# Optimization experiments

Hardware: AMD Instinct MI355X
Metric: run time of the kernel (lower is better)

## Reference

```python
"""One inference step of a 2-layer hybrid decoder trunk (interleaved mixers) for a prompt group and a sample group that share weights.

Layer i uses token mixer (i mod 2): even layers use sliding-window grouped-query attention (window 128) with learned per-head attention sinks and ALiBi, computed in banded 128-blocks; odd layers use a Griffin recurrent block (GeLU gate branch, width-4 causal depthwise conv, RG-LRU). Every layer: x += mixer(rmsnorm(x)); x += swiglu(rmsnorm(x)). Final RMSNorm.

Inputs:
  x_prompt   (BATCH, SEQ, D_MODEL)          positions 0..SEQ-1
  x_sample   (DEC_BATCH, DEC_SEQ, D_MODEL)  positions PAST_LEN..PAST_LEN+DEC_SEQ-1
  cache_k, cache_v (N_ATTN_LAYERS, DEC_BATCH, WINDOW, N_KV_HEADS, HEAD_DIM)  K/V of positions PAST_LEN-WINDOW..PAST_LEN-1
  state_conv (N_REC_LAYERS, DEC_BATCH, CONV_WIDTH-1, D_RNN)  last conv input rows
  state_h    (N_REC_LAYERS, DEC_BATCH, D_RNN)                RG-LRU hidden state
  weights (stacked over the layers that use them).
Outputs (tuple):
  y_prompt (BATCH, SEQ, D_MODEL), y_sample (DEC_BATCH, DEC_SEQ, D_MODEL),
  new_k_prompt, new_v_prompt (N_ATTN_LAYERS, BATCH, WINDOW, N_KV_HEADS, HEAD_DIM),
  new_k_sample, new_v_sample (N_ATTN_LAYERS, DEC_BATCH, WINDOW, N_KV_HEADS, HEAD_DIM),
  new_conv_prompt (N_REC_LAYERS, BATCH, CONV_WIDTH-1, D_RNN), new_h_prompt (N_REC_LAYERS, BATCH, D_RNN),
  new_conv_sample (N_REC_LAYERS, DEC_BATCH, CONV_WIDTH-1, D_RNN), new_h_sample (N_REC_LAYERS, DEC_BATCH, D_RNN).
"""
import jax, jax.numpy as jnp
from jax import lax

D_MODEL = 1024
BATCH = 4
SEQ = 8192
DEPTH = 2
DEC_BATCH = 128
DEC_SEQ = 4

N_HEADS = 16
N_KV_HEADS = 4
HEAD_DIM = 64
GROUP = N_HEADS // N_KV_HEADS
WINDOW = 128
BLOCK = WINDOW
D_RNN = D_MODEL
N_LRU_BLOCKS = 4
LRU_BLOCK = D_RNN // N_LRU_BLOCKS
CONV_WIDTH = 4
LRU_C = 8.0
D_FF = -(-8 * D_MODEL // (3 * 256)) * 256
N_ATTN_LAYERS = (DEPTH + 1) // 2
N_REC_LAYERS = DEPTH // 2
EPS = 1e-6
NEG_INF = -1e30


def rms_norm(x, g):
    xf = x.astype(jnp.float32)
    y = xf * lax.rsqrt(jnp.mean(xf * xf, axis=-1, keepdims=True) + EPS)
    return (y * g.astype(jnp.float32)).astype(x.dtype)


def alibi_slopes():
    return 2.0 ** (-8.0 * jnp.arange(1, N_HEADS + 1, dtype=jnp.float32) / N_HEADS)


def qkv_proj(h, w_qkv):
    B, T, _ = h.shape
    qkv = h @ w_qkv
    q = qkv[..., :N_HEADS * HEAD_DIM].reshape(B, T, N_KV_HEADS, GROUP, HEAD_DIM)
    k = qkv[..., N_HEADS * HEAD_DIM:(N_HEADS + N_KV_HEADS) * HEAD_DIM].reshape(B, T, N_KV_HEADS, HEAD_DIM)
    v = qkv[..., (N_HEADS + N_KV_HEADS) * HEAD_DIM:].reshape(B, T, N_KV_HEADS, HEAD_DIM)
    return q, k, v


def sink_attend(q, k, v, dist, valid, sinks):
    s = jnp.einsum('...qkgd,...skd->...kgqs', q, k, preferred_element_type=jnp.float32) * (HEAD_DIM ** -0.5)
    slopes = alibi_slopes().reshape(N_KV_HEADS, GROUP, 1, 1)
    s = jnp.where(valid, s - slopes * dist.astype(jnp.float32), NEG_INF)
    sink = jnp.broadcast_to(sinks.astype(jnp.float32).reshape(N_KV_HEADS, GROUP, 1, 1), s.shape[:-1] + (1,))
    p = jax.nn.softmax(jnp.concatenate([s, sink], axis=-1), axis=-1)[..., :-1]
    return jnp.einsum('...kgqs,...skd->...qkgd', p.astype(v.dtype), v)


def swa_prompt(h, w_qkv, w_o, sinks):
    B, S, _ = h.shape
    nb = S // BLOCK
    q, k, v = qkv_proj(h, w_qkv)
    qb = q.reshape(B, nb, BLOCK, N_KV_HEADS, GROUP, HEAD_DIM)
    kb = k.reshape(B, nb, BLOCK, N_KV_HEADS, HEAD_DIM)
    vb = v.reshape(B, nb, BLOCK, N_KV_HEADS, HEAD_DIM)
    zk = jnp.zeros_like(kb[:, :1])
    kk = jnp.concatenate([jnp.concatenate([zk, kb[:, :-1]], axis=1), kb], axis=2)
    vv = jnp.concatenate([jnp.concatenate([zk, vb[:, :-1]], axis=1), vb], axis=2)
    qi = jnp.arange(BLOCK)[:, None]
    si = jnp.arange(2 * BLOCK)[None, :]
    dist = qi - si + BLOCK
    band = (dist >= 0) & (dist <= WINDOW)
    key_pos = jnp.arange(nb)[:, None, None] * BLOCK - BLOCK + si
    valid = (band[None] & (key_pos >= 0))[:, None, None]
    o = sink_attend(qb, kk, vv, dist, valid, sinks)
    y = o.reshape(B, S, N_HEADS * HEAD_DIM) @ w_o
    return y, k[:, S - WINDOW:], v[:, S - WINDOW:]


def swa_sample(h, cache_k, cache_v, w_qkv, w_o, sinks):
    B, T, _ = h.shape
    q, k, v = qkv_proj(h, w_qkv)
    kk = jnp.concatenate([cache_k.astype(k.dtype), k], axis=1)
    vv = jnp.concatenate([cache_v.astype(v.dtype), v], axis=1)
    qi = jnp.arange(T)[:, None]
    si = jnp.arange(WINDOW + T)[None, :]
    dist = qi - si + WINDOW
    valid = (dist >= 0) & (dist <= WINDOW)
    o = sink_attend(q, kk, vv, dist, valid, sinks)
    y = o.reshape(B, T, N_HEADS * HEAD_DIM) @ w_o
    return y, kk[:, T:], vv[:, T:]


def lru_combine(left, right):
    a1, b1 = left
    a2, b2 = right
    return a1 * a2, a2 * b1 + b2


def recurrent_block(h, conv_state, h0, w_in, conv_w, conv_b, w_rg, b_rg, w_ig, b_ig, lam, w_out):
    B, T, _ = h.shape
    gate, xb = jnp.split(h @ w_in, 2, axis=-1)
    xp = jnp.concatenate([conv_state.astype(xb.dtype), xb], axis=1)
    xc = sum((xp[:, j:j + T] * conv_w[j] for j in range(CONV_WIDTH)), conv_b)
    xr = xc.reshape(B, T, N_LRU_BLOCKS, LRU_BLOCK)
    r = jax.nn.sigmoid(jnp.einsum('btnc,ncd->btnd', xr, w_rg) + b_rg.reshape(N_LRU_BLOCKS, LRU_BLOCK)).reshape(B, T, D_RNN)
    i = jax.nn.sigmoid(jnp.einsum('btnc,ncd->btnd', xr, w_ig) + b_ig.reshape(N_LRU_BLOCKS, LRU_BLOCK)).reshape(B, T, D_RNN)
    log_a = -LRU_C * r.astype(jnp.float32) * jax.nn.softplus(-lam.astype(jnp.float32))
    a = jnp.exp(log_a)
    b = jnp.sqrt(-jnp.expm1(2.0 * log_a)) * (i * xc).astype(jnp.float32)
    b = b.at[:, 0].add(a[:, 0] * h0.astype(jnp.float32))
    _, hs = lax.associative_scan(lru_combine, (a, b), axis=1)
    y = (hs.astype(h.dtype) * jax.nn.gelu(gate)) @ w_out
    return y, xp[:, T:], hs[:, -1]


def swiglu(h, w_in, w_out):
    g, u = jnp.split(h @ w_in, 2, axis=-1)
    return (jax.nn.silu(g) * u) @ w_out


def setup_inputs(seed: int = 0) -> dict:
    key = jax.random.key(seed)
    ks = jax.random.split(key, 24)
    f32 = jnp.float32
    nrm = lambda k, shape, s: jax.random.normal(k, shape, f32) * s
    qkv_w = (N_HEADS + 2 * N_KV_HEADS) * HEAD_DIM
    u = jax.random.uniform(ks[20], (N_REC_LAYERS, D_RNN), f32, minval=0.9, maxval=0.999)
    a_base = u ** (1.0 / LRU_C)
    return {
        "x_prompt": nrm(ks[0], (BATCH, SEQ, D_MODEL), 1.0),
        "x_sample": nrm(ks[1], (DEC_BATCH, DEC_SEQ, D_MODEL), 1.0),
        "cache_k": nrm(ks[2], (N_ATTN_LAYERS, DEC_BATCH, WINDOW, N_KV_HEADS, HEAD_DIM), 1.0),
        "cache_v": nrm(ks[3], (N_ATTN_LAYERS, DEC_BATCH, WINDOW, N_KV_HEADS, HEAD_DIM), 1.0),
        "state_conv": nrm(ks[4], (N_REC_LAYERS, DEC_BATCH, CONV_WIDTH - 1, D_RNN), 1.0),
        "state_h": nrm(ks[5], (N_REC_LAYERS, DEC_BATCH, D_RNN), 0.5),
        "attn_norm": 1.0 + nrm(ks[6], (N_ATTN_LAYERS, D_MODEL), 0.02),
        "w_qkv": nrm(ks[7], (N_ATTN_LAYERS, D_MODEL, qkv_w), D_MODEL ** -0.5),
        "w_attn_out": nrm(ks[8], (N_ATTN_LAYERS, N_HEADS * HEAD_DIM, D_MODEL), (N_HEADS * HEAD_DIM) ** -0.5),
        "attn_sinks": nrm(ks[9], (N_ATTN_LAYERS, N_HEADS), 1.0),
        "rec_norm": 1.0 + nrm(ks[10], (N_REC_LAYERS, D_MODEL), 0.02),
        "w_rec_in": nrm(ks[11], (N_REC_LAYERS, D_MODEL, 2 * D_RNN), D_MODEL ** -0.5),
        "conv_w": nrm(ks[12], (N_REC_LAYERS, CONV_WIDTH, D_RNN), CONV_WIDTH ** -0.5),
        "conv_b": nrm(ks[13], (N_REC_LAYERS, D_RNN), 0.1),
        "w_rgate": nrm(ks[14], (N_REC_LAYERS, N_LRU_BLOCKS, LRU_BLOCK, LRU_BLOCK), LRU_BLOCK ** -0.5),
        "b_rgate": nrm(ks[15], (N_REC_LAYERS, D_RNN), 0.1),
        "w_igate": nrm(ks[16], (N_REC_LAYERS, N_LRU_BLOCKS, LRU_BLOCK, LRU_BLOCK), LRU_BLOCK ** -0.5),
        "b_igate": nrm(ks[17], (N_REC_LAYERS, D_RNN), 0.1),
        "lru_lambda": jnp.log(a_base) - jnp.log1p(-a_base),
        "w_rec_out": nrm(ks[18], (N_REC_LAYERS, D_RNN, D_MODEL), D_RNN ** -0.5),
        "ffn_norm": 1.0 + nrm(ks[19], (DEPTH, D_MODEL), 0.02),
        "w_ffn_in": nrm(ks[21], (DEPTH, D_MODEL, 2 * D_FF), D_MODEL ** -0.5),
        "w_ffn_out": nrm(ks[22], (DEPTH, D_FF, D_MODEL), D_FF ** -0.5),
        "final_norm": 1.0 + nrm(ks[23], (D_MODEL,), 0.02),
    }


def reference(x_prompt, x_sample, cache_k, cache_v, state_conv, state_h, attn_norm, w_qkv, w_attn_out, attn_sinks, rec_norm, w_rec_in, conv_w, conv_b, w_rgate, b_rgate, w_igate, b_igate, lru_lambda, w_rec_out, ffn_norm, w_ffn_in, w_ffn_out, final_norm):
    xp, xs = x_prompt, x_sample
    nk_p, nv_p, nk_s, nv_s = [], [], [], []
    nc_p, nh_p, nc_s, nh_s = [], [], [], []
    for layer in range(DEPTH):
        j = layer // 2
        if layer % 2 == 0:
            yp, kp, vp = swa_prompt(rms_norm(xp, attn_norm[j]), w_qkv[j], w_attn_out[j], attn_sinks[j])
            ys, ks_, vs_ = swa_sample(rms_norm(xs, attn_norm[j]), cache_k[j], cache_v[j], w_qkv[j], w_attn_out[j], attn_sinks[j])
            nk_p.append(kp); nv_p.append(vp); nk_s.append(ks_); nv_s.append(vs_)
        else:
            rec_w = (w_rec_in[j], conv_w[j], conv_b[j], w_rgate[j], b_rgate[j], w_igate[j], b_igate[j], lru_lambda[j], w_rec_out[j])
            zc = jnp.zeros((xp.shape[0], CONV_WIDTH - 1, D_RNN), xp.dtype)
            zh = jnp.zeros((xp.shape[0], D_RNN), jnp.float32)
            yp, cp, hp = recurrent_block(rms_norm(xp, rec_norm[j]), zc, zh, *rec_w)
            ys, cs, hs = recurrent_block(rms_norm(xs, rec_norm[j]), state_conv[j], state_h[j], *rec_w)
            nc_p.append(cp); nh_p.append(hp); nc_s.append(cs); nh_s.append(hs)
        xp = xp + yp
        xs = xs + ys
        xp = xp + swiglu(rms_norm(xp, ffn_norm[layer]), w_ffn_in[layer], w_ffn_out[layer])
        xs = xs + swiglu(rms_norm(xs, ffn_norm[layer]), w_ffn_in[layer], w_ffn_out[layer])
    y_prompt = rms_norm(xp, final_norm)
    y_sample = rms_norm(xs, final_norm)
    return (y_prompt, y_sample, jnp.stack(nk_p), jnp.stack(nv_p), jnp.stack(nk_s), jnp.stack(nv_s), jnp.stack(nc_p), jnp.stack(nh_p), jnp.stack(nc_s), jnp.stack(nh_s))
```

## Files before the change

kernel.hip:

```cpp
#include <hip/hip_runtime.h>
#include <cstdio>
#include <cstdint>
namespace pg8 {
#define PG8_LAS __attribute__((address_space(3)))
typedef unsigned short bf16_t;
typedef short bf16x8 __attribute__((ext_vector_type(8)));
typedef float f32x4 __attribute__((ext_vector_type(4)));
typedef unsigned u32x4 __attribute__((ext_vector_type(4)));
constexpr int BM = 256, BK = 64, HALF = 128, HTB = HALF * BK * 2  , STAGE_BYTES = 8 * HTB, NXCD = 8;

__host__ __device__ __forceinline__ int lds_byte(int r, int c) { const int st = (r >> 4) * 2 + (c >> 5), rr = r & 15, cc = c & 31, ob = rr * 64 + cc * 2; return st * 1024 + (ob ^ (((ob >> 9) & 1) << 5)); }
__host__ __device__ __forceinline__ void stage_rc(int b, int& R, int& C) { const int st = b / 1024, sb = b % 1024, swz = sb ^ (((sb >> 9) & 1) << 5); R = (st >> 1) * 16 + swz / 64; C = (st & 1) * 32 + (swz % 64) / 2; }
__host__ __device__ __forceinline__ int perm32(int rho) { const int n = rho >> 4, i = rho & 15; return 8 * (i >> 2) + 4 * n + (i & 3); }

struct Unit { int pm, pn; };
struct Gemm { const bf16_t* A; const bf16_t* Bt; int K, lda, ldb, acol_shift, acol_bytes;
    __device__ __forceinline__ const char* abase(const Unit& u) const { return (const char*)A + (size_t)u.pm * 512 * lda + (size_t)((u.pn >> acol_shift) * acol_bytes); }
    __device__ __forceinline__ const char* bbase(const Unit& u) const { return (const char*)Bt + (size_t)u.pn * 512 * ldb; } };

struct StaticOrder {
    int nM, nN, nwg, G, c, WGM;
    __host__ __device__ void init(int M, int N, int G_, int c_, int wgm = 16) { nM = M / BM; nN = N / BM; nwg = nM * nN; G = G_; c = c_; WGM = wgm; }
    __host__ __device__ bool next(int i, Unit& u) const {
        const long L = (long)i * G + c; if (L >= nwg) return false;
        int wgid = (int)L; { const int q = nwg / NXCD, r = nwg % NXCD, xcd = wgid % NXCD, off = wgid / NXCD; wgid = (xcd < r ? xcd * (q + 1) : r * (q + 1) + (xcd - r) * q) + off; }
        const int nig = WGM * nN, gid = wgid / nig, fm = gid * WGM, gsz = (nM - fm) < WGM ? (nM - fm) : WGM;
        u.pm = fm + ((wgid % nig) % gsz); u.pn = (wgid % nig) / gsz; return true;
    }
    __device__ __forceinline__ void a_ready(const Unit&) const {}
    __device__ __forceinline__ void done(const Unit&) const {}
};

#ifndef PG_ZEROC
#define PG_ZEROC 1
#endif
template <class Epi, class Sched, bool ALIGN_EPI = false, bool SP2 = false>
__device__ __forceinline__ void gemm_phase(PG8_LAS unsigned char* lds, const int wid, const Gemm g, const Sched& S, const Epi& E) {
    unsigned z_ = 0u; asm volatile("" : "+v"(z_));
    const int lane = (int)__builtin_amdgcn_mbcnt_hi(~0u, __builtin_amdgcn_mbcnt_lo(~0u, z_)), tid = wid * 64 + lane, wr = wid >> 2, wc = wid & 3, fr = lane & 15, fq = lane >> 4;
#if defined(PROBE_K2) && PROBE_K2
    const int K = g.K, ntr = K / BK, nt = 2 * ntr;
#define PG8_KT(t_) ((t_) % ntr)
#else
    const int K = g.K, nt = K / BK;
#define PG8_KT(t_) (t_)
#endif
    unsigned voffA[2], voffB[2];
#pragma unroll
    for (int i = 0; i < 2; ++i) { int R, C; stage_rc(tid * 16 + i * 8192, R, C); const int Rb = Epi::PERM ? ((R & ~31) + perm32(R & 31)) : R;
        voffA[i] = (unsigned)(((R >> 4) * (g.lda >> 5) + (C >> 5)) * 1024 + (R & 15) * 64 + (C & 31) * 2); voffB[i] = (unsigned)(((Rb >> 4) * (g.ldb >> 5) + (C >> 5)) * 1024 + (Rb & 15) * 64 + (C & 31) * 2); }
    const size_t kstep = 2048, kstepB = 2048;
    const size_t hstepA = (size_t)HALF * g.lda * 2, hstepB = (size_t)HALF * g.ldb * 2;

    const unsigned ldsw = (unsigned)wid * 1024u;
    const int aoff = lds_byte(wr * 64 + fr, fq * 8), boff = lds_byte(wc * 32 + fr, fq * 8);
#define PG8_SA(b, h) (((b) * 2 + (h)) * HTB)
#define PG8_SB(b, h) ((4 + (b) * 2 + (h)) * HTB)
#define PG8_STAGE(bufoff, gbase, voff) do { _Pragma("unroll") for (int _i = 0; _i < 2; ++_i) \
        __builtin_amdgcn_global_load_lds((const unsigned*)((const char*)(gbase) + (voff)[_i]), (PG8_LAS unsigned*)(lds + (bufoff) + ldsw + _i * 8192), 16, 0, 0); } while (0)
#define PG8_LDA(dst, b, h) do { _Pragma("unroll") for (int m = 0; m < 4; ++m) _Pragma("unroll") for (int k = 0; k < 2; ++k) dst[m][k] = *(const PG8_LAS bf16x8*)(lds + PG8_SA(b, h) + aoff + m * 2048 + k * 1024); } while (0)
#define PG8_LDB(dst, b, h) do { _Pragma("unroll") for (int n = 0; n < 2; ++n) _Pragma("unroll") for (int k = 0; k < 2; ++k) dst[n][k] = *(const PG8_LAS bf16x8*)(lds + PG8_SB(b, h) + boff + n * 2048 + k * 1024); } while (0)
#define PG8_MMA(ai, bj, At, Bt) do { PG8_PRIO(1); _Pragma("unroll") for (int m = 0; m < 4; ++m) _Pragma("unroll") for (int n = 0; n < 2; ++n) _Pragma("unroll") for (int k = 0; k < 2; ++k) \
        { acc[ai][bj][m][n] = __builtin_amdgcn_mfma_f32_16x16x32_bf16(Bt[n][k], At[m][k], acc[ai][bj][m][n], 0, 0, 0); PG8_MMA_AGAIN(ai, bj, m, n, k, At, Bt) } PG8_PRIO(0); } while (0)
#define PG8_MMAZ(ai, bj, At, Bt) do { PG8_PRIO(1); _Pragma("unroll") for (int m = 0; m < 4; ++m) _Pragma("unroll") for (int n = 0; n < 2; ++n) \
        { asm("v_mfma_f32_16x16x32_bf16 %0, %1, %2, 0" : "=&v"(acc[ai][bj][m][n]) : "v"(Bt[n][0]), "v"(At[m][0])); \
          acc[ai][bj][m][n] = __builtin_amdgcn_mfma_f32_16x16x32_bf16(Bt[n][1], At[m][1], acc[ai][bj][m][n], 0, 0, 0); } PG8_PRIO(0); } while (0)
#if defined(PROBE_MMA2) && PROBE_MMA2
#define PG8_MMA_AGAIN(ai, bj, m, n, k, At, Bt) acc[ai][bj][m][n] = __builtin_amdgcn_mfma_f32_16x16x32_bf16(Bt[n][k], At[m][k], acc[ai][bj][m][n], 0, 0, 0);
#else
#define PG8_MMA_AGAIN(ai, bj, m, n, k, At, Bt)
#endif
#if defined(PG_STATIC_PRIO) && PG_STATIC_PRIO
#define PG8_PRIO(x)
#else
#define PG8_PRIO(x) __builtin_amdgcn_s_setprio(x)
#endif
#define PG8_WAIT_V(n) asm volatile("s_waitcnt vmcnt(" #n ")" ::: "memory")
#define PG8_WAIT_L(n) asm volatile("s_waitcnt lgkmcnt(" #n ")" ::: "memory")
#define PG8_BAR __builtin_amdgcn_s_barrier()
#define PG8_SCHED __builtin_amdgcn_sched_barrier(0)
#define PG8_SP2SEQ(PG8_MA_, PG8_MB_) \
            PG8_LDB(B0, 0, 0); PG8_LDB(B1, 0, 1); PG8_SCHED; PG8_LDA(At, 0, 0); PG8_STAGE(PG8_SA(1, 1), a1 + hstepA, voffA); \
            PG8_WAIT_V(8); PG8_WAIT_L(0); PG8_BAR; PG8_MA_(0, 0, At, B0); PG8_MA_(0, 1, At, B1); PG8_BAR; PG8_SCHED; \
            PG8_LDA(At, 0, 1); PG8_STAGE(PG8_SB(0, 0), b2, voffB); PG8_STAGE(PG8_SB(0, 1), b2 + hstepB, voffB); PG8_STAGE(PG8_SA(0, 0), a2, voffA); \
            PG8_WAIT_V(8); PG8_WAIT_L(0); PG8_BAR; PG8_MA_(1, 0, At, B0); PG8_MA_(1, 1, At, B1); PG8_BAR; PG8_SCHED; \
            PG8_LDB(B0, 1, 0); PG8_LDB(B1, 1, 1); PG8_SCHED; PG8_LDA(At, 1, 0); PG8_STAGE(PG8_SA(0, 1), a2 + hstepA, voffA); \
            PG8_WAIT_V(8); PG8_WAIT_L(0); PG8_BAR; PG8_MB_(0, 0, At, B0); PG8_MB_(0, 1, At, B1); PG8_BAR; PG8_SCHED; \
            PG8_LDA(At, 1, 1); PG8_STAGE(PG8_SB(1, 0), b3, voffB); PG8_STAGE(PG8_SB(1, 1), b3 + hstepB, voffB); PG8_STAGE(PG8_SA(1, 0), a3, voffA); \
            PG8_WAIT_V(8); PG8_WAIT_L(0); PG8_BAR; PG8_MB_(1, 0, At, B0); PG8_MB_(1, 1, At, B1); PG8_BAR; PG8_SCHED;
    Unit cur, nxt; int ui = 0;
    if (!S.next(0, cur)) return;
#if defined(PG_STATIC_PRIO) && PG_STATIC_PRIO
    if (wr == (PG_STATIC_PRIO - 1)) __builtin_amdgcn_s_setprio(1);
#endif
    f32x4 acc[2][2][4][2];
    if constexpr (!SP2 || !PG_ZEROC) {
#pragma unroll
    for (int a = 0; a < 2; ++a)
#pragma unroll
        for (int b = 0; b < 2; ++b)
#pragma unroll
            for (int m = 0; m < 4; ++m)
#pragma unroll
                for (int n = 0; n < 2; ++n) acc[a][b][m][n] = (f32x4){0.f, 0.f, 0.f, 0.f};
    }
    bf16x8 At[4][2], B0[2][2], B1[2][2];
    const char* cA = g.abase(cur); const char* cB = g.bbase(cur);
    S.a_ready(cur);
    E.first_unit(cur, wid);
    if constexpr (SP2) {
        PG8_STAGE(PG8_SB(0, 0), cB, voffB); PG8_STAGE(PG8_SB(0, 1), cB + hstepB, voffB); PG8_STAGE(PG8_SA(0, 0), cA, voffA); PG8_STAGE(PG8_SA(0, 1), cA + hstepA, voffA);
        if (wr == 1) PG8_BAR;
        PG8_WAIT_V(2); PG8_BAR;
        PG8_STAGE(PG8_SB(1, 0), cB + kstepB, voffB); PG8_STAGE(PG8_SA(1, 0), cA + kstep, voffA); PG8_STAGE(PG8_SB(1, 1), cB + hstepB + kstepB, voffB);
        PG8_WAIT_V(6); PG8_BAR;
    } else {
        PG8_STAGE(PG8_SB(0, 0), cB, voffB); PG8_STAGE(PG8_SA(0, 0), cA, voffA); PG8_STAGE(PG8_SB(0, 1), cB + hstepB, voffB); PG8_STAGE(PG8_SA(0, 1), cA + hstepA, voffA);
        if (wr == 1) PG8_BAR;
        PG8_WAIT_V(4); PG8_BAR;
        PG8_STAGE(PG8_SB(1, 0), cB + kstepB, voffB); PG8_STAGE(PG8_SA(1, 0), cA + kstep, voffA); PG8_STAGE(PG8_SB(1, 1), cB + hstepB + kstepB, voffB);
        PG8_WAIT_V(6); PG8_BAR;
    }
    for (;;) {
        const bool has_next = S.next(ui + 1, nxt);
        const char* nA = has_next ? g.abase(nxt) : cA; const char* nB = has_next ? g.bbase(nxt) : cB;
#define PG8_PRE(t) \
            const bool last = ((t) == nt - 2); \
            const char* a1 = cA + (size_t)PG8_KT((t) + 1) * kstep;                                             \
            const char* a2 = last ? nA : cA + (size_t)PG8_KT((t) + 2) * kstep; const char* b2 = last ? nB : cB + (size_t)PG8_KT((t) + 2) * kstepB;     \
            const char* a3 = a2 + kstep; const char* b3 = b2 + kstepB;                                \
            if (last && has_next) S.a_ready(nxt);
        if constexpr (SP2 && PG_ZEROC) { PG8_PRE(0) PG8_SP2SEQ(PG8_MMAZ, PG8_MMA) }
        for (int t = (SP2 && PG_ZEROC) ? 2 : 0; t < nt; t += 2) {
            PG8_PRE(t)
            if constexpr (SP2) {
                PG8_SP2SEQ(PG8_MMA, PG8_MMA)
            } else {
            PG8_LDB(B0, 0, 0); PG8_SCHED; PG8_LDA(At, 0, 0); PG8_STAGE(PG8_SA(1, 1), a1 + hstepA, voffA);
            PG8_WAIT_L(8); PG8_BAR; PG8_WAIT_L(0); PG8_MMA(0, 0, At, B0); PG8_BAR; PG8_SCHED;
            PG8_LDB(B1, 0, 1); PG8_STAGE(PG8_SB(0, 0), b2, voffB);
            PG8_BAR; PG8_WAIT_L(0); PG8_MMA(0, 1, At, B1); PG8_BAR;
            PG8_LDA(At, 0, 1); PG8_STAGE(PG8_SA(0, 0), a2, voffA);
            PG8_BAR; PG8_WAIT_L(0); PG8_MMA(1, 0, At, B0); PG8_BAR; PG8_SCHED;
            PG8_STAGE(PG8_SB(0, 1), b2 + hstepB, voffB);
            PG8_WAIT_V(6); PG8_BAR; PG8_MMA(1, 1, At, B1); PG8_BAR;
            PG8_LDB(B0, 1, 0); PG8_SCHED; PG8_LDA(At, 1, 0); PG8_STAGE(PG8_SA(0, 1), a2 + hstepA, voffA);
            PG8_WAIT_L(8); PG8_BAR; PG8_WAIT_L(0); PG8_MMA(0, 0, At, B0); PG8_BAR; PG8_SCHED;
            PG8_LDB(B1, 1, 1); PG8_STAGE(PG8_SB(1, 0), b3, voffB);
            PG8_BAR; PG8_WAIT_L(0); PG8_MMA(0, 1, At, B1); PG8_BAR;
            PG8_LDA(At, 1, 1); PG8_STAGE(PG8_SA(1, 0), a3, voffA);
            PG8_BAR; PG8_WAIT_L(0); PG8_MMA(1, 0, At, B0); PG8_BAR; PG8_SCHED;
            PG8_STAGE(PG8_SB(1, 1), b3 + hstepB, voffB);
            PG8_WAIT_V(6); PG8_BAR; PG8_MMA(1, 1, At, B1); PG8_BAR;
            }
        }
        if constexpr (ALIGN_EPI) { if (wr == 0) PG8_BAR; }
        if constexpr (!Epi::AFTER_DRAIN) { E(acc, cur, nxt, has_next, ui, wr, wc, fr, fq);
#if defined(PROBE_EPI2) && PROBE_EPI2
            if constexpr (Epi::IDEMP) E(acc, cur, nxt, has_next, ui, wr, wc, fr, fq);
#endif
            S.done(cur); }
        if (!has_next) break;
        if constexpr (!SP2 || !PG_ZEROC) {
#pragma unroll
        for (int a = 0; a < 2; ++a)
#pragma unroll
            for (int b = 0; b < 2; ++b)
#pragma unroll
                for (int m = 0; m < 4; ++m)
#pragma unroll
                    for (int n = 0; n < 2; ++n) acc[a][b][m][n] = (f32x4){0.f, 0.f, 0.f, 0.f};
        }
        cur = nxt; cA = nA; cB = nB; ++ui;
        if constexpr (ALIGN_EPI) { if (wr == 1) PG8_BAR; }
    }
#if defined(PG_STATIC_PRIO) && PG_STATIC_PRIO
    __builtin_amdgcn_s_setprio(0);
#endif
    PG8_WAIT_V(0);
    if constexpr (!ALIGN_EPI) { if (wr == 0) PG8_BAR; }
    PG8_BAR;
    if constexpr (Epi::AFTER_DRAIN) { E.fused(acc, cur, wr, wc, fr, fq, lds, wid, lane); S.done(cur); }
#undef PG8_KT
#undef PG8_SA
#undef PG8_SB
#undef PG8_STAGE
#undef PG8_LDA
#undef PG8_LDB
#undef PG8_MMA
#undef PG8_MMAZ
#undef PG8_PRE
#undef PG8_SP2SEQ
#undef PG8_PRIO
#undef PG8_WAIT_V
#undef PG8_WAIT_L
#undef PG8_BAR
#undef PG8_SCHED
}
}

constexpr int D = 1024, BATCH = 4, SEQ = 8192, DECB = 128, DECT = 4;
constexpr int MP = BATCH * SEQ, MS = DECB * DECT, M = MP + MS;
constexpr int NH = 16, NKV = 4, HD = 64, DFF = 2816, NQKV = 1536;
constexpr float EPS = 1e-6f, LOG2E = 1.4426950408889634f, C2 = 0.125f * LOG2E;
constexpr size_t OFF_Y = 0, OFF_NK_P = 34078720, OFF_NV_P = 34209792, OFF_NK_S = 34340864, OFF_NV_S = 38535168,
                 OFF_NC_P = 42729472, OFF_NH_P = 42741760, OFF_NC_S = 42745856, OFF_NH_S = 43139072;
constexpr size_t MiB = 1u << 20;
constexpr size_t WS_CTL = 0, CTL_ZERO_BYTES = 32768;
constexpr size_t WS_WQKV = 2 * MiB, WS_WO = 5 * MiB, WS_WFI0 = 7 * MiB, WS_WFO0 = 18 * MiB, WS_WRI = 24 * MiB, WS_WG = 28 * MiB, WS_WRO = 29 * MiB, WS_WFI1 = 31 * MiB, WS_WFO1 = 42 * MiB;
constexpr size_t WS_SSS = 48 * MiB + (size_t)33280 * 32;
constexpr size_t WS_SS = 48 * MiB;
constexpr size_t WS_SLA = 51 * MiB, WS_HT = 52 * MiB;
constexpr size_t WS_XB = 56 * MiB;
constexpr size_t WS_R = 128 * MiB;
constexpr size_t WS_Q = WS_R, WS_K = WS_R + 65 * MiB, WS_V = WS_R + 82 * MiB, WS_O = WS_R + 99 * MiB;
constexpr size_t WS_H = WS_R;
constexpr size_t WS_GG = WS_R, WS_XBC = WS_R + 65 * MiB, WS_XC = WS_R + 130 * MiB, WS_LA = WS_R + 195 * MiB, WS_BB = WS_R + 260 * MiB;
constexpr size_t WS_SUBS = WS_R + 326 * MiB, WS_SUBH = WS_R + 330 * MiB;
constexpr size_t WS_END = WS_R + 334 * MiB;
static_assert(WS_END <= 512 * MiB, "ws map");
constexpr int CW_TMO = 0, CW_BAR = 4096;
constexpr int RING_BYTES = 131072, LDSCTL_OFF = RING_BYTES, MISC_OFF = LDSCTL_OFF + 320, LDS_BYTES = 147456;
constexpr int NWAVES = 8;
#ifndef WGM_FI
#define WGM_FI 8
#endif
#ifndef WGM_FO
#define WGM_FO 8
#endif
#ifndef WGM_OT
#define WGM_OT 16
#endif
#define WGM_OF(N_, K_) ((N_) == 2 * DFF ? WGM_FI : ((K_) == DFF ? WGM_FO : WGM_OT))

#define GAS __attribute__((address_space(1)))
#define LAS __attribute__((address_space(3)))
typedef unsigned short bf16;
typedef unsigned v4u __attribute__((ext_vector_type(4)));
typedef unsigned v2u __attribute__((ext_vector_type(2)));
typedef float f32x4 __attribute__((ext_vector_type(4)));
typedef float f32x2 __attribute__((ext_vector_type(2)));
typedef float f32x16 __attribute__((ext_vector_type(16)));
typedef short bf16x8 __attribute__((ext_vector_type(8)));
typedef short s16x4 __attribute__((ext_vector_type(4)));
typedef _Float16 h16x2 __attribute__((ext_vector_type(2)));
typedef _Float16 h16x8 __attribute__((ext_vector_type(8)));
typedef GAS unsigned gu32;
#define RLX_AGENT __ATOMIC_RELAXED, __HIP_MEMORY_SCOPE_AGENT
#define LDS_WAIT() asm volatile("s_waitcnt lgkmcnt(0)" ::: "memory")
#define VM_WAIT() asm volatile("s_waitcnt vmcnt(0)" ::: "memory")
__device__ __forceinline__ unsigned f2bf(float f) { unsigned u = __builtin_bit_cast(unsigned, f); return (u + 0x7fffu + ((u >> 16) & 1u)) >> 16; }
typedef float f32x2_t_ __attribute__((ext_vector_type(2))); typedef __bf16 bf16x2_t_ __attribute__((ext_vector_type(2)));
__device__ __forceinline__ unsigned pk2(float lo, float hi) { f32x2_t_ v = {lo, hi}; bf16x2_t_ b = __builtin_convertvector(v, bf16x2_t_); return __builtin_bit_cast(unsigned, b); }
__device__ __forceinline__ v4u pack8(f32x4 a, f32x4 b) { v4u w; w.x = pk2(a[0], a[1]); w.y = pk2(a[2], a[3]); w.z = pk2(b[0], b[1]); w.w = pk2(b[2], b[3]); return w; }
__device__ __forceinline__ float bf2f(unsigned short b) { return __builtin_bit_cast(float, (unsigned)b << 16); }
__device__ __forceinline__ float bflo(unsigned w) { return __builtin_bit_cast(float, w << 16); }
__device__ __forceinline__ float bfhi(unsigned w) { return __builtin_bit_cast(float, w & 0xffff0000u); }
__device__ __forceinline__ float ex2(float x) { return __builtin_amdgcn_exp2f(x); }
__device__ __forceinline__ float rcpf_(float x) { return __builtin_amdgcn_rcpf(x); }
__device__ __forceinline__ float wave_sum(float v) {
#pragma unroll
    for (int o = 1; o < 64; o <<= 1) v += __shfl_xor(v, o);
    return v;
}
__device__ __forceinline__ float wave_max(float v) {
#pragma unroll
    for (int o = 1; o < 64; o <<= 1) v = fmaxf(v, __shfl_xor(v, o));
    return v;
}

__device__ __forceinline__ unsigned blk_off(int row, int col, int kdim) { return ((unsigned)(row >> 4) * (unsigned)(kdim >> 5) + (unsigned)(col >> 5)) * 512u + (unsigned)((row & 15) * 32 + (col & 31)); }
__device__ __forceinline__ int xb_lane_id() { unsigned z = 0u; asm volatile("" : "+v"(z)); return (int)__builtin_amdgcn_mbcnt_hi(~0u, __builtin_amdgcn_mbcnt_lo(~0u, z)); }
#define XB_T0(b) ((b).wave == 0 && xb_lane_id() == 0)
#define XB_TMO      128
#define XB_XCNT(j)  (256  + 64 * (j))
#define XB_XSUB(j)  (1280 + 64 * (j))
#define XB_XGEN(j)  (2304 + 64 * (j))
#define XB_TOP      3328
#define XB_TOPGEN   3392
#define XCD_BAR_WORDS 3456
#define XB_SPIN_CAP (1u << 18)

__device__ __forceinline__ unsigned xb_ld(unsigned* p)              { return __hip_atomic_load(p, __ATOMIC_RELAXED, __HIP_MEMORY_SCOPE_AGENT); }
__device__ __forceinline__ unsigned xb_add(unsigned* p, unsigned v) { return __hip_atomic_fetch_add(p, v, __ATOMIC_RELAXED, __HIP_MEMORY_SCOPE_AGENT); }
__device__ __forceinline__ unsigned xb_xcc_id() { return (unsigned)__builtin_amdgcn_s_getreg((3 << 11) | 20) & 0xFu; }
#define XB_SPIN(cond, bar) do { unsigned _sp = 0; while (cond) { __builtin_amdgcn_s_sleep(1); \
    if ((++_sp & 255u) == 0u) { if (xb_ld(&(bar)[XB_TMO])) break; if (_sp > XB_SPIN_CAP) { atomicAdd(&(bar)[XB_TMO], 1u); break; } } } } while (0)

struct XcdBarrier {
    unsigned* bar; unsigned x; unsigned G; int wave;
    volatile LAS unsigned* st;
};

__device__ __forceinline__ XcdBarrier xcd_barrier_post(unsigned* bar, volatile LAS unsigned* st, int wave, unsigned G) {
    XcdBarrier b; b.bar = bar; b.x = xb_xcc_id(); b.st = st; b.G = G; b.wave = wave;
    if (XB_T0(b)) (void)xb_add(&bar[XB_XCNT(b.x)], 1u);
    return b;
}
__device__ __forceinline__ void xcd_barrier_complete(unsigned* bar, unsigned x, const unsigned G, unsigned& nloc, unsigned& nx) {
    unsigned sum, cnt, mine, sp = 0u;
    for (;;) {
        sum = 0u; cnt = 0u; mine = 0u;
#pragma unroll
        for (unsigned j = 0; j < 16; ++j) { const unsigned c = xb_ld(&bar[XB_XCNT(j)]); sum += c; cnt += (c > 0u) ? 1u : 0u; mine = (j == x) ? c : mine; }
        if (sum == G) break;
        __builtin_amdgcn_s_sleep(1);
        if ((++sp & 255u) == 0u) { if (xb_ld(&bar[XB_TMO])) break; if (sp > XB_SPIN_CAP) { atomicAdd(&bar[XB_TMO], 1u); break; } }
    }
    nloc = mine > 0u ? mine : 1u; nx = cnt > 0u ? cnt : 1u;
}

__device__ __forceinline__ void xcd_barrier(const XcdBarrier& b) {
    asm volatile("s_waitcnt vmcnt(0)" ::: "memory");
    __syncthreads();
    if (XB_T0(b)) {
        unsigned* bar = b.bar;
        __builtin_amdgcn_s_waitcnt(0);
        unsigned nloc = b.st[0], nx = b.st[1];
        if (nloc == 0u) { xcd_barrier_complete(bar, b.x, b.G, nloc, nx); b.st[0] = nloc; b.st[1] = nx; }
        const unsigned old = xb_add(&bar[XB_XSUB(b.x)], 1u);
        const unsigned gen = old / nloc;
        if (old + 1u == (gen + 1u) * nloc) {
            __builtin_amdgcn_fence(__ATOMIC_RELEASE, "agent");
            asm volatile("s_waitcnt vmcnt(0)" ::: "memory");
            const unsigned og = xb_add(&bar[XB_TOP], 1u);
            const unsigned tg = og / nx;
            if (og + 1u == (tg + 1u) * nx) xb_add(&bar[XB_TOPGEN], 1u);
            else XB_SPIN(xb_ld(&bar[XB_TOPGEN]) == tg, bar);
            __builtin_amdgcn_fence(__ATOMIC_ACQUIRE, "agent");
            xb_add(&bar[XB_XGEN(b.x)], 1u);
            asm volatile("s_waitcnt vmcnt(0)" ::: "memory");
        } else {
            XB_SPIN(xb_ld(&bar[XB_XGEN(b.x)]) == gen, bar);
            __builtin_amdgcn_fence(__ATOMIC_ACQUIRE, "agent");
            asm volatile("s_waitcnt vmcnt(0)" ::: "memory");
        }
    }
    __syncthreads();
}

typedef __attribute__((address_space(4))) const unsigned char* kptr_t;
template <class T> __device__ __forceinline__ T karg(int byte_off) { return *(const __attribute__((address_space(4))) T*)((kptr_t)__builtin_amdgcn_kernarg_segment_ptr() + byte_off); }
#define KIN(k) karg<const float*>(8 * (k))
#define KOUT() karg<float*>(192)
#define KWS() karg<unsigned char*>(200)
__device__ __forceinline__ int lane_id_opaque() { unsigned z = 0u; asm volatile("" : "+v"(z)); return (int)__builtin_amdgcn_mbcnt_hi(~0u, __builtin_amdgcn_mbcnt_lo(~0u, z)); }
struct Frame {
    LAS unsigned char* lds;
    volatile LAS unsigned* MISC;
    int wave, vcu, G, dry;
};

__device__ __forceinline__ int rowmap(int mode, int moff, int n) {
    if (mode == 0) return n + moff;
    if (mode == 1) return n < DFF ? 256 * (n >> 7) + (n & 127) : 256 * ((n - DFF) >> 7) + 128 + ((n - DFF) & 127);
    return moff + 256 * (n >> 7) + (n & 127);
}
__device__ __forceinline__ void tr_item(const float* W, int ldw, int N, const float* gain, bf16* WT, int ldt, int mode, int moff, LAS float* scr, int item, int lane) {
    const int nblk = N / 32, kb = item / nblk, nb = item % nblk, k0 = 64 * kb, n0 = 32 * nb;
    f32x4 v[8]; float gn[8];
#pragma unroll
    for (int i = 0; i < 8; ++i) { const int kk = 8 * i + (lane >> 3); v[i] = *(const f32x4*)(W + (size_t)(k0 + kk) * ldw + n0 + 4 * (lane & 7)); gn[i] = gain ? gain[k0 + kk] : 1.0f; }
#pragma unroll
    for (int i = 0; i < 8; ++i) { const int kk = 8 * i + (lane >> 3); LAS float* d = scr + kk * 33 + 4 * (lane & 7); d[0] = v[i].x * gn[i]; d[1] = v[i].y * gn[i]; d[2] = v[i].z * gn[i]; d[3] = v[i].w * gn[i]; }
    LDS_WAIT(); asm volatile("" ::: "memory");
    const int c = lane & 7;
#pragma unroll
    for (int j = 0; j < 4; ++j) { const int n = (lane >> 3) + 8 * j; const LAS float* s = scr + (8 * c) * 33 + n;
        v4u o; o.x = pk2(s[0 * 33], s[1 * 33]); o.y = pk2(s[2 * 33], s[3 * 33]); o.z = pk2(s[4 * 33], s[5 * 33]); o.w = pk2(s[6 * 33], s[7 * 33]);
        const int wr_ = rowmap(mode, moff, n0 + n), wk_ = k0 + 8 * c;
        *(GAS v4u*)(WT + ((size_t)(wr_ >> 4) * (ldt >> 5) + (wk_ >> 5)) * 512 + (wr_ & 15) * 32 + (wk_ & 31)) = o; }
    LDS_WAIT(); asm volatile("" ::: "memory");
}
__device__ __forceinline__ void p0_prologue(Frame& F) {
    LAS float* scr = (LAS float*)(F.lds + F.wave * 16384);
    const int lane = lane_id_opaque();
    const int gw = F.vcu * NWAVES + F.wave, NGW = F.G * NWAVES;
    constexpr int I_QKV = 16 * 48, I_O = 16 * 32, I_FI = 16 * 176, I_FO = 44 * 32, I_RI = 16 * 64, I_G = 4 * 8, I_RO = 16 * 32;
    constexpr int NITEMS = I_QKV + I_O + 2 * I_FI + 2 * I_FO + I_RI + 8 * I_G + I_RO;
    unsigned char* ws = KWS();
    for (int it = gw; it < NITEMS; it += NGW) {
        int r = it;
        if (r < I_QKV) { tr_item(KIN(7), NQKV, NQKV, KIN(6), (bf16*)(ws + WS_WQKV), D, 0, 0, scr, r, lane); continue; } r -= I_QKV;
        if (r < I_O) { tr_item(KIN(8), D, D, nullptr, (bf16*)(ws + WS_WO), D, 0, 0, scr, r, lane); continue; } r -= I_O;
        if (r < I_FI) { tr_item(KIN(21), 2 * DFF, 2 * DFF, KIN(20), (bf16*)(ws + WS_WFI0), D, 1, 0, scr, r, lane); continue; } r -= I_FI;
        if (r < I_FI) { tr_item(KIN(21) + (size_t)D * 2 * DFF, 2 * DFF, 2 * DFF, KIN(20) + D, (bf16*)(ws + WS_WFI1), D, 1, 0, scr, r, lane); continue; } r -= I_FI;
        if (r < I_FO) { tr_item(KIN(22), D, D, nullptr, (bf16*)(ws + WS_WFO0), DFF, 0, 0, scr, r, lane); continue; } r -= I_FO;
        if (r < I_FO) { tr_item(KIN(22) + (size_t)DFF * D, D, D, nullptr, (bf16*)(ws + WS_WFO1), DFF, 0, 0, scr, r, lane); continue; } r -= I_FO;
        if (r < I_RI) { tr_item(KIN(11), 2048, 2048, KIN(10), (bf16*)(ws + WS_WRI), D, 0, 0, scr, r, lane); continue; } r -= I_RI;
        if (r < 8 * I_G) { const int q = r / I_G, blk = q >> 1, ig = q & 1;
            tr_item((ig ? KIN(16) : KIN(14)) + (size_t)blk * 65536, 256, 256, nullptr, (bf16*)(ws + WS_WG), 256, 2, 512 * blk + 128 * ig, scr, r % I_G, lane); continue; } r -= 8 * I_G;
        tr_item(KIN(19), D, D, nullptr, (bf16*)(ws + WS_WRO), D, 0, 0, scr, r, lane);
    }
    bf16* XB = (bf16*)(ws + WS_XB); float* SS = (float*)(ws + WS_SS);
    for (int m0 = 2 * gw; m0 < M; m0 += 2 * NGW) {
        const int m1 = m0 + 1;
        const float* xrow0 = m0 < MP ? KIN(0) + (size_t)m0 * D : KIN(1) + (size_t)(m0 - MP) * D;
        const float* xrow1 = m1 < MP ? KIN(0) + (size_t)m1 * D : KIN(1) + (size_t)(m1 - MP) * D;
        f32x4 v[2][2], w[2][2]; float s0 = 0.f, s1 = 0.f;
#pragma unroll
        for (int j = 0; j < 2; ++j) { const int col = 8 * lane + 512 * j;
            v[j][0] = *(const GAS f32x4*)(xrow0 + col); v[j][1] = *(const GAS f32x4*)(xrow0 + col + 4); w[j][0] = *(const GAS f32x4*)(xrow1 + col); w[j][1] = *(const GAS f32x4*)(xrow1 + col + 4); }
#pragma unroll
        for (int j = 0; j < 2; ++j)
#pragma unroll
            for (int n = 0; n < 2; ++n) { s0 += (v[j][n].x * v[j][n].x + v[j][n].y * v[j][n].y) + (v[j][n].z * v[j][n].z + v[j][n].w * v[j][n].w);
                s1 += (w[j][n].x * w[j][n].x + w[j][n].y * w[j][n].y) + (w[j][n].z * w[j][n].z + w[j][n].w * w[j][n].w); }
        s0 = wave_sum(s0); s1 = wave_sum(s1);
#pragma unroll
        for (int j = 0; j < 2; ++j) { const int col = 8 * lane + 512 * j;
            *(GAS v4u*)(XB + blk_off(m0, col, D)) = pack8(v[j][0], v[j][1]); *(GAS v4u*)(XB + blk_off(m1, col, D)) = pack8(w[j][0], w[j][1]); }
        if (m0 < MP) {
            if (lane < 2) *(GAS f32x4*)(SS + (size_t)m0 * 8 + 4 * lane) = (f32x4){lane == 0 ? s0 : 0.f, 0.f, 0.f, 0.f};
            else if (lane < 4) *(GAS f32x4*)(SS + (size_t)m1 * 8 + 4 * (lane - 2)) = (f32x4){lane == 2 ? s1 : 0.f, 0.f, 0.f, 0.f};
        } else if (lane < 8) {
            *(GAS f32x4*)((float*)(ws + WS_SSS) + (size_t)(m0 - MP) * 16 + 4 * lane) = (f32x4){lane == 0 ? s0 : (lane == 4 ? s1 : 0.f), 0.f, 0.f, 0.f}; }
    }
    {
        const int gt = gw * 64 + lane, NGT = NGW * 64; constexpr int PER_B = 31744 / 4;
        constexpr int TOT = 2 * DECB * PER_B;
        for (int i0 = gt; i0 < TOT; i0 += 4 * NGT) {
            f32x4 val[4]; float* dst[4];
#pragma unroll
            for (int q = 0; q < 4; ++q) { const int i = i0 + q * NGT; const int ic = i < TOT ? i : i0;
                const int which = ic / (DECB * PER_B), r = ic % (DECB * PER_B), b = r / PER_B, e = r % PER_B;
                const float* src = (which ? KIN(3) : KIN(2)) + (size_t)b * 32768 + 1024 + (size_t)e * 4;
                dst[q] = KOUT() + (which ? OFF_NV_S : OFF_NK_S) + (size_t)b * 32768 + (size_t)e * 4;
                val[q] = *(const GAS f32x4*)src; }
#pragma unroll
            for (int q = 0; q < 4; ++q) if (i0 + q * NGT < TOT) *(GAS f32x4*)dst[q] = val[q];
        }
    }
}

using pg8::Unit;
__device__ __forceinline__ float msq_of(f32x4 a, f32x4 b) { const f32x2 s = ((f32x2){a.x, a.y} + (f32x2){a.z, a.w}) + ((f32x2){b.x, b.y} + (f32x2){b.z, b.w}); return (s.x + s.y) * (1.0f / D) + EPS; }
__device__ __forceinline__ float rstd_of(f32x4 a, f32x4 b) { return __builtin_amdgcn_rsqf(msq_of(a, b)); }
#ifndef ST_BUF
#define ST_BUF 0
#endif
#if ST_BUF
typedef __amdgpu_buffer_rsrc_t rsrc_t;
__device__ __forceinline__ rsrc_t ws_rsrc(unsigned char* ws) { return __builtin_amdgcn_make_buffer_rsrc(ws, 0, 0x20000000, 0x00020000); }
__device__ __forceinline__ void st16_wt(rsrc_t r, size_t byte_off, v4u v) { __builtin_amdgcn_raw_buffer_store_b128(v, r, (int)byte_off, 0, 0); }
#else
typedef unsigned char* rsrc_t;
__device__ __forceinline__ rsrc_t ws_rsrc(unsigned char* ws) { return ws; }
__device__ __forceinline__ void st16_wt(rsrc_t r, size_t byte_off, v4u v) { *(v4u*)(r + byte_off) = v; }
#endif
struct NoPre {};
struct OpQKV { static constexpr bool CUSTOM = false, PAIRED = false, NEEDS_RSTD = true, HAS_SS = false, WANTS_MSQ = false; typedef NoPre Pre;
    rsrc_t R; const float* SS; float* out;
    __device__ __forceinline__ void init() { unsigned char* ws = KWS(); out = KOUT(); R = ws_rsrc(ws); SS = (const float*)(ws + WS_SS); }
    __device__ __forceinline__ void prep(int, int) {}
    __device__ __forceinline__ Pre preload(int, int, int) const { return Pre{}; }
    __device__ __forceinline__ float apply(int row, int pn, int c, float rs, f32x4 v0, f32x4 v1, const Pre&) const {
        v0 = v0 * rs; v1 = v1 * rs;
        if (pn < 4) { v0 = v0 * C2; v1 = v1 * C2; st16_wt(R, WS_Q + blk_off(row, pn * 256 + c, D) * 2, pack8(v0, v1)); }
        else { st16_wt(R, (pn == 4 ? WS_K : WS_V) + blk_off(row, c, 256) * 2, pack8(v0, v1));
            float* o = nullptr;
            if (row < MP) { const int t = row & (SEQ - 1); if (t >= SEQ - 128) o = out + (pn == 4 ? OFF_NK_P : OFF_NV_P) + (size_t)((row >> 13) * 128 + t - (SEQ - 128)) * 256 + c; }
            else { const int rr = row - MP; o = out + (pn == 4 ? OFF_NK_S : OFF_NV_S) + (size_t)((rr >> 2) * 128 + 124 + (rr & 3)) * 256 + c; }
            if (o) { *(f32x4*)o = v0; *(f32x4*)(o + 4) = v1; } }
        return 0.f; }
};
struct OpRes { static constexpr bool CUSTOM = false, PAIRED = false, NEEDS_RSTD = false, HAS_SS = true, WANTS_MSQ = false; struct Pre { v4u w; };
    bf16* XB; float* SS; rsrc_t R;
    __device__ __forceinline__ void init() { unsigned char* ws = KWS(); XB = (bf16*)(ws + WS_XB); SS = (float*)(ws + WS_SS); R = ws_rsrc(ws); }
    __device__ __forceinline__ void prep(int, int) {}
    __device__ __forceinline__ Pre preload(int row, int pn, int c) const { Pre p; p.w = *(const v4u*)(XB + blk_off(row, pn * 256 + c, D)); return p; }
    __device__ __forceinline__ float apply(int row, int pn, int c, float, f32x4 v0, f32x4 v1, const Pre& p) const {
        const v4u w = p.w;
        v0[0] += bflo(w.x); v0[1] += bfhi(w.x); v0[2] += bflo(w.y); v0[3] += bfhi(w.y); v1[0] += bflo(w.z); v1[1] += bfhi(w.z); v1[2] += bflo(w.w); v1[3] += bfhi(w.w);
        st16_wt(R, WS_XB + blk_off(row, pn * 256 + c, D) * 2, pack8(v0, v1));
        const f32x4 sq = v0 * v0 + v1 * v1; return (sq[0] + sq[1]) + (sq[2] + sq[3]); }
};
struct OpSwiglu { static constexpr bool CUSTOM = false, PAIRED = true, NEEDS_RSTD = true, HAS_SS = false, WANTS_MSQ = true; typedef NoPre Pre;
    rsrc_t R; const float* SS;
    __device__ __forceinline__ void init() { unsigned char* ws = KWS(); R = ws_rsrc(ws); SS = (const float*)(ws + WS_SS); }
    __device__ __forceinline__ void prep(int, int) {}
    __device__ __forceinline__ Pre preload(int, int, int) const { return Pre{}; }
    __device__ __forceinline__ void apply2(int row, int pn, int c, float msq, f32x4 g0, f32x4 g1, f32x4 u0, f32x4 u1, const Pre&) const {
        const float c1 = -LOG2E * __builtin_amdgcn_rsqf(msq);
        const f32x4 x0 = g0 * c1, x1 = g1 * c1;
        const f32x4 e0 = {ex2(x0[0]), ex2(x0[1]), ex2(x0[2]), ex2(x0[3])}, e1 = {ex2(x1[0]), ex2(x1[1]), ex2(x1[2]), ex2(x1[3])};
        const f32x4 d0 = e0 * msq + msq, d1 = e1 * msq + msq;
        const f32x4 q0 = {rcpf_(d0[0]), rcpf_(d0[1]), rcpf_(d0[2]), rcpf_(d0[3])}, q1 = {rcpf_(d1[0]), rcpf_(d1[1]), rcpf_(d1[2]), rcpf_(d1[3])};
        const f32x4 h0 = (g0 * u0) * q0, h1 = (g1 * u1) * q1;
        st16_wt(R, WS_H + blk_off(row, pn * 128 + c, DFF) * 2, pack8(h0, h1));
#if defined(PROBE_ST2) && PROBE_ST2
        st16_wt(R, WS_LA + blk_off(row & 16383, pn * 128 + c, DFF) * 2, pack8(h1, h0));
#endif
    }
};
template <int K> __device__ __forceinline__ float dpp_hist(float cur, float prev) {
    const int o = __builtin_amdgcn_update_dpp(0, __builtin_bit_cast(int, prev), 0x120 + K, 0xf, 0xf, true);
    const int r = __builtin_amdgcn_update_dpp(o, __builtin_bit_cast(int, cur), 0x110 + K, 0xf, 0xf, false);
    return __builtin_bit_cast(float, r); }
__device__ __forceinline__ f32x4 gelu_tanh4(f32x4 g) { constexpr float K0 = -2.0f * LOG2E * 0.7978845608028654f, K1 = K0 * 0.044715f;
    const f32x4 t = (g * g) * K1 + K0, z = t * g; const f32x4 d = (f32x4){ex2(z[0]), ex2(z[1]), ex2(z[2]), ex2(z[3])} + 1.0f;
    return g * (f32x4){rcpf_(d[0]), rcpf_(d[1]), rcpf_(d[2]), rcpf_(d[3])}; }
__device__ __forceinline__ float gelu_tanh_f(float g) { const float z = 0.7978845608028654f * (g + 0.044715f * g * g * g); return g * rcpf_(1.0f + ex2(-2.0f * LOG2E * z)); }
struct OpRecIn { static constexpr bool CUSTOM = true, PAIRED = false, NEEDS_RSTD = true, HAS_SS = false, WANTS_MSQ = false; typedef NoPre Pre;
    rsrc_t R; unsigned char* W; const float* SS; float* out;
    __device__ __forceinline__ void init() { unsigned char* ws = KWS(); out = KOUT(); R = ws_rsrc(ws); W = ws; SS = (const float*)(ws + WS_SS); }
    __device__ __forceinline__ void prep(int, int) {}
    __device__ __forceinline__ Pre preload(int, int, int) const { return Pre{}; }
    __device__ __forceinline__ float apply(int, int, int, float, f32x4, f32x4, const Pre&) const { return 0.f; }
    __device__ __forceinline__ void custom(const f32x4 (&acc)[2][2][4][2], const Unit& u, int wr, int wc, int fr, int fq, const float (&rsv)[2][4]) const {
        const int pn = u.pn, c0 = wc * 32 + 8 * fq;
        if (pn < 4) {
#pragma unroll
            for (int ai = 0; ai < 2; ++ai)
#pragma unroll
                for (int m = 0; m < 4; ++m) { const int row = u.pm * 256 + ai * 128 + wr * 64 + m * 16 + fr; const float rs = rsv[ai][m];
#pragma unroll
                    for (int bj = 0; bj < 2; ++bj) { f32x4 v0 = acc[ai][bj][m][0] * rs, v1 = acc[ai][bj][m][1] * rs;
                        v0 = gelu_tanh4(v0); v1 = gelu_tanh4(v1);
                        st16_wt(R, WS_GG + blk_off(row, pn * 256 + bj * 128 + c0, D) * 2, pack8(v0, v1)); } }
        } else {
            const float* cwp = KIN(12); const float* cbp = KIN(13);
#pragma unroll
            for (int bj = 0; bj < 2; ++bj)
#pragma unroll
              for (int n = 0; n < 2; ++n) { const int col = (pn - 4) * 256 + bj * 128 + c0 + 4 * n;
                asm volatile("" ::: "memory");
                const f32x4 cb = *(const f32x4*)(cbp + col), w0 = *(const f32x4*)(cwp + col), w1 = *(const f32x4*)(cwp + D + col), w2 = *(const f32x4*)(cwp + 2 * D + col), w3 = *(const f32x4*)(cwp + 3 * D + col);
#pragma unroll
                for (int ai = 0; ai < 2; ++ai) { f32x4 prev = (f32x4){0.f, 0.f, 0.f, 0.f};
#pragma unroll
                    for (int m = 0; m < 4; ++m) { const int row = u.pm * 256 + ai * 128 + wr * 64 + m * 16 + fr;
                        const f32x4 cur = acc[ai][bj][m][n] * rsv[ai][m]; f32x4 h1, h2, h3;
#pragma unroll
                        for (int e = 0; e < 4; ++e) { h1[e] = dpp_hist<1>(cur[e], prev[e]); h2[e] = dpp_hist<2>(cur[e], prev[e]); h3[e] = dpp_hist<3>(cur[e], prev[e]); }
                        const f32x4 xc = cb + w3 * cur + w2 * h1 + w1 * h2 + w0 * h3; prev = cur;
                        if (m > 0 || fr >= 3) { v2u w; w.x = pk2(xc[0], xc[1]); w.y = pk2(xc[2], xc[3]); *(v2u*)(W + WS_XC + blk_off(row, col, D) * 2) = w; }
                        if ((m == 0 && fr < 3) || (m == 3 && fr >= 13)) { v2u w; w.x = pk2(cur[0], cur[1]); w.y = pk2(cur[2], cur[3]); *(v2u*)(W + WS_XBC + ((size_t)row * D + col) * 2) = w; }
                        const int t = row & (SEQ - 1);
                        if (t >= SEQ - 3) *(f32x4*)(out + OFF_NC_P + (size_t)((row >> 13) * 3 + t - (SEQ - 3)) * D + col) = cur;
                        asm volatile("" ::: "memory"); } } }
        }
    }
    __device__ __forceinline__ void custom_sk(int row, int r, int uc, int pn, int c, f32x4 v0, f32x4 v1, LAS float* T0, float rs) const {
        v0 = v0 * rs; v1 = v1 * rs;
        if (pn < 4) {
            v0 = gelu_tanh4(v0); v1 = gelu_tanh4(v1);
            st16_wt(R, WS_GG + blk_off(row, pn * 256 + c, D) * 2, pack8(v0, v1));
        } else { *(LAS f32x4*)(T0 + r * 132 + uc) = v0; *(LAS f32x4*)(T0 + r * 132 + uc + 4) = v1; }
        __syncthreads();
        if (pn >= 4) { const int rr = row - MP, t = rr & 3, bsm = rr >> 2, col = (pn - 4) * 256 + c;
            const float* cwp = KIN(12); const float* cbp = KIN(13); const float* cs = KIN(4);
            f32x4 x0 = *(const f32x4*)(cbp + col), x1 = *(const f32x4*)(cbp + col + 4);
            x0 = x0 + *(const f32x4*)(cwp + 3 * D + col) * v0; x1 = x1 + *(const f32x4*)(cwp + 3 * D + col + 4) * v1;
#pragma unroll
            for (int k = 1; k <= 3; ++k) { f32x4 h0, h1;
                if (t >= k) { h0 = *(const LAS f32x4*)(T0 + (r - k) * 132 + uc); h1 = *(const LAS f32x4*)(T0 + (r - k) * 132 + uc + 4); }
                else { const float* p = cs + ((size_t)bsm * 3 + (t + 3 - k)) * D + col; h0 = *(const f32x4*)p; h1 = *(const f32x4*)(p + 4); }
                x0 = x0 + *(const f32x4*)(cwp + (3 - k) * D + col) * h0; x1 = x1 + *(const f32x4*)(cwp + (3 - k) * D + col + 4) * h1; }
            st16_wt(R, WS_XC + blk_off(row, col, D) * 2, pack8(x0, x1));
            if (t >= 1) { float* o = out + OFF_NC_S + (size_t)(bsm * 3 + t - 1) * D + col; *(f32x4*)o = v0; *(f32x4*)(o + 4) = v1; } }
    }
};
struct OpGates { static constexpr bool CUSTOM = false, PAIRED = true, NEEDS_RSTD = false, HAS_SS = false, WANTS_MSQ = false; struct Pre { v4u w; };
    const bf16* XC; rsrc_t R; const float* SS; f32x4 brL[2], biL[2], c8[2];
    __device__ __forceinline__ void init() { unsigned char* ws = KWS(); XC = (const bf16*)(ws + WS_XC); R = ws_rsrc(ws); SS = nullptr; }
    __device__ __forceinline__ void prep(int pn, int c) { const int d0 = (pn >> 1) * 256 + (pn & 1) * 128 + c; const float* brg = KIN(15); const float* big = KIN(17); const float* lam = KIN(18);
#pragma unroll
        for (int e = 0; e < 8; ++e) { brL[e >> 2][e & 3] = LOG2E * brg[d0 + e]; biL[e >> 2][e & 3] = LOG2E * big[d0 + e]; const float ee = ex2(-lam[d0 + e] * LOG2E);
            const float sp = ee > 0.03f ? __logf(1.0f + ee) : ee * (1.0f + ee * (-0.5f + ee * (0.33333334f - 0.25f * ee))); c8[e >> 2][e & 3] = -8.0f * LOG2E * sp; } }
    __device__ __forceinline__ Pre preload(int row, int pn, int c) const { Pre p; p.w = *(const v4u*)(XC + blk_off(row, (pn >> 1) * 256 + (pn & 1) * 128 + c, D)); return p; }
    __device__ __forceinline__ void apply2(int row, int pn, int c, float, f32x4 r0, f32x4 r1, f32x4 i0, f32x4 i1, const Pre& p) const {
        const int d0 = (pn >> 1) * 256 + (pn & 1) * 128 + c;
        const v4u xw = p.w;
        const f32x4 xc[2] = {(f32x4){bflo(xw.x), bfhi(xw.x), bflo(xw.y), bfhi(xw.y)}, (f32x4){bflo(xw.z), bfhi(xw.z), bflo(xw.w), bfhi(xw.w)}};
        h16x8 la8, bb8;
#pragma unroll
        for (int hh = 0; hh < 2; ++hh) {
            const f32x4 tr = (hh ? r1 : r0) * LOG2E + brL[hh], ti = (hh ? i1 : i0) * LOG2E + biL[hh];
            const f32x4 er = (f32x4){ex2(-tr[0]), ex2(-tr[1]), ex2(-tr[2]), ex2(-tr[3])} + 1.0f, ei = (f32x4){ex2(-ti[0]), ex2(-ti[1]), ex2(-ti[2]), ex2(-ti[3])} + 1.0f;
            const f32x4 r = {rcpf_(er[0]), rcpf_(er[1]), rcpf_(er[2]), rcpf_(er[3])}, ig = {rcpf_(ei[0]), rcpf_(ei[1]), rcpf_(ei[2]), rcpf_(ei[3])};
            const f32x4 la2 = r * c8[hh];
            const f32x4 b = ig * xc[hh];
#pragma unroll
            for (int e = 0; e < 4; ++e) { la8[4 * hh + e] = (_Float16)la2[e]; bb8[4 * hh + e] = (_Float16)b[e]; } }
        st16_wt(R, WS_LA + blk_off(row, d0, D) * 2, __builtin_bit_cast(v4u, la8)); st16_wt(R, WS_BB + blk_off(row, d0, D) * 2, __builtin_bit_cast(v4u, bb8)); }
};
constexpr int RSB_OFF = LDSCTL_OFF + 1024 + 4096;
constexpr int RED_OFF = LDSCTL_OFF + 1024;
template <class Op> struct Epi8 { static constexpr bool PERM = true, AFTER_DRAIN = false, IDEMP = !Op::HAS_SS;
    LAS unsigned char* lds;
    __device__ __forceinline__ void first_unit(const Unit& u, int wid) const {
        if constexpr (Op::NEEDS_RSTD) { const int t = wid * 64 + lane_id_opaque();
            if (t < 256) { const float* sp = (const float*)(KWS() + WS_SS) + (unsigned)(u.pm * 256 + t) * 8u; ((LAS float*)(lds + RSB_OFF))[t] = msq_of(*(const f32x4*)sp, *(const f32x4*)(sp + 4)); } } }
    __device__ __forceinline__ void operator()(const f32x4 (&acc_in)[2][2][4][2], const Unit& u, const Unit& nu, bool has_next, int ui, int wr, int wc, int, int) const {
        const int lane_ = lane_id_opaque(), fr = lane_ & 15, fq = lane_ >> 4;
        Op op; op.init();
        const int pn = u.pn, c0 = wc * 32 + 8 * fq;
        op.prep(pn, c0);
#if (defined(PROBE_K2) && PROBE_K2) || (defined(PROBE_MMA2) && PROBE_MMA2)
        f32x4 acc[2][2][4][2];
#pragma unroll
        for (int a_ = 0; a_ < 2; ++a_)
#pragma unroll
            for (int b_ = 0; b_ < 2; ++b_)
#pragma unroll
                for (int m_ = 0; m_ < 4; ++m_)
#pragma unroll
                    for (int n_ = 0; n_ < 2; ++n_) acc[a_][b_][m_][n_] = acc_in[a_][b_][m_][n_] * 0.5f;
#else
        const f32x4 (&acc)[2][2][4][2] = acc_in;
#endif
        LAS float* red = (LAS float*)(lds + RED_OFF);
        f32x4 nsa = (f32x4){0.f, 0.f, 0.f, 0.f}, nsb = nsa;
        const int tq_ = (wr * 4 + wc) * 64 + lane_; const bool nprep_ = Op::NEEDS_RSTD && has_next && tq_ < 256;
        if constexpr (Op::NEEDS_RSTD) { if (nprep_) { const float* sp_ = op.SS + (unsigned)(nu.pm * 256 + tq_) * 8u; nsa = *(const f32x4*)sp_; nsb = *(const f32x4*)(sp_ + 4); } }
        float msv[2][4];
        if constexpr (Op::NEEDS_RSTD) { const LAS float* rsb_ = (const LAS float*)(lds + RSB_OFF) + (ui & 1) * 256 + wr * 64 + fr;
#pragma unroll
            for (int ai = 0; ai < 2; ++ai)
#pragma unroll
                for (int m = 0; m < 4; ++m) msv[ai][m] = rsb_[ai * 128 + m * 16]; }
        if constexpr (Op::CUSTOM) { float rsv[2][4];
#pragma unroll
            for (int ai = 0; ai < 2; ++ai)
#pragma unroll
                for (int m = 0; m < 4; ++m) rsv[ai][m] = __builtin_amdgcn_rsqf(msv[ai][m]);
            asm volatile("" ::: "memory");
            op.custom(acc, u, wr, wc, fr, fq, rsv);
            if (nprep_) ((LAS float*)(lds + RSB_OFF))[((ui + 1) & 1) * 256 + tq_] = msq_of(nsa, nsb);
            return; }
        typename Op::Pre pa[2][4], pb[2][4];
#pragma unroll
        for (int ai = 0; ai < 2; ++ai)
#pragma unroll
            for (int m = 0; m < 4; ++m) { const int row = u.pm * 256 + ai * 128 + wr * 64 + m * 16 + fr;
                pa[ai][m] = op.preload(row, pn, c0); if constexpr (!Op::PAIRED) pb[ai][m] = op.preload(row, pn, 128 + c0); }
#pragma unroll
        for (int ai = 0; ai < 2; ++ai) {
#pragma unroll
            for (int m = 0; m < 4; ++m) { const int rl = ai * 128 + wr * 64 + m * 16 + fr, row = u.pm * 256 + rl;
                float rs = 1.0f; if constexpr (Op::NEEDS_RSTD) rs = Op::WANTS_MSQ ? msv[ai][m] : __builtin_amdgcn_rsqf(msv[ai][m]);
                if constexpr (Op::PAIRED) op.apply2(row, pn, c0, rs, acc[ai][0][m][0], acc[ai][0][m][1], acc[ai][1][m][0], acc[ai][1][m][1], pa[ai][m]);
                else { float ssq = op.apply(row, pn, c0, rs, acc[ai][0][m][0], acc[ai][0][m][1], pa[ai][m]) + op.apply(row, pn, 128 + c0, rs, acc[ai][1][m][0], acc[ai][1][m][1], pb[ai][m]);
                    if constexpr (Op::HAS_SS) { ssq += __shfl_xor(ssq, 16); ssq += __shfl_xor(ssq, 32); if (fq == 0) red[rl * 4 + wc] = ssq; } } }
            asm volatile("" ::: "memory");
        }
        if constexpr (Op::NEEDS_RSTD) { if (nprep_) ((LAS float*)(lds + RSB_OFF))[((ui + 1) & 1) * 256 + tq_] = msq_of(nsa, nsb); }
        if constexpr (Op::HAS_SS) {
            asm volatile("s_waitcnt lgkmcnt(0)" ::: "memory"); __builtin_amdgcn_s_barrier(); asm volatile("" ::: "memory");
            const int t = (wr * 4 + wc) * 64 + lane_;
            if (t < 256) { const f32x4 r = *(const LAS f32x4*)(red + t * 4); *(f32x2*)(op.SS + (size_t)(u.pm * 256 + t) * 8 + 2 * pn) = (f32x2){r.x + r.y, r.z + r.w}; }
        }
    }
};
#ifndef PROBE_SK_RES
#define PROBE_SK_RES 0
#endif
#define SK_LOAD(fa, fb, bi) do { _Pragma("unroll") for (int i_ = 0; i_ < 4; ++i_) { fa[i_] = *(const bf16x8*)(ap + ((bi) * 2 + (i_ >> 1)) * 512 + 16 * (i_ & 1)); \
        fb[i_][0] = *(const bf16x8*)(bp + ((bi) * 2 + (i_ >> 1)) * 512 + 16 * (i_ & 1)); fb[i_][1] = *(const bf16x8*)(bp + (size_t)ldb * 32 + ((bi) * 2 + (i_ >> 1)) * 512 + 16 * (i_ & 1)); } } while (0)
#define SK_MMA(fa, fb) do { _Pragma("unroll") for (int i_ = 0; i_ < 4; ++i_) { acc0 = __builtin_amdgcn_mfma_f32_32x32x16_bf16(fa[i_], fb[i_][0], acc0, 0, 0, 0); acc1 = __builtin_amdgcn_mfma_f32_32x32x16_bf16(fa[i_], fb[i_][1], acc1, 0, 0, 0); } } while (0)
template <class Op, bool C64> __device__ __forceinline__ void skinny_phase(Frame& F, const bf16* A, int lda, int acol_shift, int acol_elems, const bf16* Bt, int ldb, int K, int npn, int kbeg, int kend) {
    static_assert(!C64 || (!Op::PAIRED && !Op::CUSTOM), "64-column units: plain ops only");
    static_assert(!Op::HAS_SS || C64, "row statistics of the sample rows: 16 slots, all rewritten by the 64-column units of a residual GEMM");
    constexpr int NS = C64 ? 8 : 4, TW = C64 ? 68 : 132, SK_T = 32 * TW, USH = C64 ? 6 : 5, JM = C64 ? 3 : 1;
    const int lane = lane_id_opaque(), wid = F.wave, tid = wid * 64 + lane;
    LAS float* T = (LAS float*)F.lds;
    const int kh = C64 ? wid : (wid & 3), cg = C64 ? 0 : (wid >> 2), r32 = lane & 31, hi = lane >> 5;
    const int nbt = K >> 6, nbase = nbt / NS, nrem = nbt - nbase * NS;
    const int nb = nbase + (kh < nrem ? 1 : 0), kst = (kh * nbase + (kh < nrem ? kh : nrem)) * 64;
    bf16x8 a0[4], b0[4][2], a1[4], b1[4][2], a2[4], b2[4][2];
    const bf16* ap = A; const bf16* bp = Bt;
#define SK_SETUP(uu) do { const int pn_ = (uu) >> USH, j_ = ((uu) >> 4) & JM, rb_ = (uu) & 15; \
        { const int m_ = MP + 32 * rb_ + r32; ap = A + ((size_t)(m_ >> 4) * (lda >> 5) + (((pn_ >> acol_shift) * acol_elems + kst) >> 5)) * 512 + (m_ & 15) * 32 + 8 * hi; } \
        { const int n_ = pn_ * 256 + (C64 ? 64 * j_ : (cg == 0 ? 64 * j_ : 128 + 64 * j_)) + r32; bp = Bt + ((size_t)(n_ >> 4) * (ldb >> 5) + (kst >> 5)) * 512 + (n_ & 15) * 32 + 8 * hi; } } while (0)
    if (kbeg >= kend) return;
    { SK_SETUP(F.vcu + kbeg * F.G); SK_LOAD(a0, b0, 0); if (nb > 1) SK_LOAD(a1, b1, 1); }
    const int uend = F.vcu + kend * F.G;
    for (int u = F.vcu + kbeg * F.G; u < uend; u += F.G) {
        const int pn = u >> USH, j = (u >> 4) & JM, rb = u & 15;
        Op op; op.init();
        const bool eact_ = !C64 || tid < 256;
        const int er_ = C64 ? ((tid >> 3) & 31) : (tid >> 4), egrp_ = C64 ? (tid & 7) : (tid & 15), erow_ = MP + 32 * rb + er_;
        const int ec_ = C64 ? 64 * j + 8 * egrp_ : (Op::PAIRED ? 64 * j + 8 * (egrp_ & 7) : (egrp_ < 8 ? 64 * j + 8 * egrp_ : 128 + 64 * j + 8 * egrp_ - 64));
        f32x4 ess0_ = (f32x4){0.f, 0.f, 0.f, 0.f}, ess1_ = ess0_;
        if constexpr (Op::NEEDS_RSTD) { const float* sp_ = (const float*)(KWS() + WS_SSS) + (size_t)(erow_ - MP) * 16;
            ess0_ = *(const f32x4*)sp_ + *(const f32x4*)(sp_ + 4); ess1_ = *(const f32x4*)(sp_ + 8) + *(const f32x4*)(sp_ + 12); }
        typename Op::Pre epre_ = op.preload(erow_, pn, ec_);
        f32x16 acc0 = {}, acc1 = {};
        if (nb > 2) SK_LOAD(a2, b2, 2);
        for (int b = 0;;) {
            __builtin_amdgcn_sched_barrier(0); SK_MMA(a0, b0); __builtin_amdgcn_sched_barrier(0);
            if (b + 3 < nb) SK_LOAD(a0, b0, b + 3);
            if (++b >= nb) break;
            __builtin_amdgcn_sched_barrier(0); SK_MMA(a1, b1); __builtin_amdgcn_sched_barrier(0);
            if (b + 3 < nb) SK_LOAD(a1, b1, b + 3);
            if (++b >= nb) break;
            __builtin_amdgcn_sched_barrier(0); SK_MMA(a2, b2); __builtin_amdgcn_sched_barrier(0);
            if (b + 3 < nb) SK_LOAD(a2, b2, b + 3);
            if (++b >= nb) break;
        }
        if (u + F.G < uend) { SK_SETUP(u + F.G); SK_LOAD(a0, b0, 0); if (nb > 1) SK_LOAD(a1, b1, 1); }
#pragma unroll
        for (int i = 0; i < 16; ++i) { const int rr = (i & 3) + 8 * (i >> 2) + 4 * hi; T[kh * SK_T + rr * TW + 64 * cg + r32] = acc0[i]; T[kh * SK_T + rr * TW + 64 * cg + 32 + r32] = acc1[i]; }
        __syncthreads();
        { const int r = er_, grp = egrp_, row = erow_;
#define SK_SUM4(p) (*(const LAS f32x4*)(p) + *(const LAS f32x4*)((p) + SK_T) + *(const LAS f32x4*)((p) + 2 * SK_T) + *(const LAS f32x4*)((p) + 3 * SK_T))
#define SK_SUMS(p) (C64 ? (SK_SUM4(p) + SK_SUM4((p) + 4 * SK_T)) : SK_SUM4(p))
          if constexpr (Op::CUSTOM) {
              const int uc = 8 * grp, c = uc < 64 ? 64 * j + uc : 128 + 64 * j + uc - 64;
              const LAS float* t0 = T + r * TW + uc;
              const f32x4 v0 = SK_SUM4(t0), v1 = SK_SUM4(t0 + 4);
              op.custom_sk(row, r, uc, pn, c, v0, v1, T, rstd_of(ess0_, ess1_));
          } else if constexpr (Op::PAIRED) {
              if (grp < 8) { const int c = 64 * j + 8 * grp; op.prep(pn, c);
                  const LAS float* t0 = T + r * TW + 8 * grp;
                  const f32x4 g0 = SK_SUM4(t0), g1 = SK_SUM4(t0 + 4), u0 = SK_SUM4(t0 + 64), u1 = SK_SUM4(t0 + 68);
                  float rs = 1.0f; if constexpr (Op::NEEDS_RSTD) rs = Op::WANTS_MSQ ? msq_of(ess0_, ess1_) : rstd_of(ess0_, ess1_);
                  op.apply2(row, pn, c, rs, g0, g1, u0, u1, epre_); }
          } else if (eact_) {
              const int uc = 8 * grp, c = ec_; op.prep(pn, c);
              const LAS float* t0 = T + r * TW + uc;
              f32x4 v0 = SK_SUMS(t0), v1 = SK_SUMS(t0 + 4);
              if (PROBE_SK_RES && F.dry) { v0 = v0 * 0.f; v1 = v1 * 0.f; }
              float rs = 1.0f; if constexpr (Op::NEEDS_RSTD) rs = rstd_of(ess0_, ess1_);
              float ssq = op.apply(row, pn, c, rs, v0, v1, epre_);
              if constexpr (Op::HAS_SS) { ssq += __shfl_xor(ssq, 1); ssq += __shfl_xor(ssq, 2); ssq += __shfl_xor(ssq, 4); if constexpr (!C64) ssq += __shfl_xor(ssq, 8);
                  if (grp == 0) ((float*)(KWS() + WS_SSS))[(size_t)(row - MP) * 16 + (C64 ? 4 * pn + j : 2 * pn + j)] = ssq; }
          } }
#undef SK_SUM4
#undef SK_SUMS
        __syncthreads();
    }
#undef SK_SETUP
}
__device__ __forceinline__ int crow(int r, int hi) { return (r & 3) + 8 * (r >> 2) + 4 * hi; }
typedef short v4i16_t __attribute__((ext_vector_type(4)));
__device__ __forceinline__ s16x4 vtr(LAS const unsigned char* p) { return __builtin_bit_cast(s16x4, __builtin_amdgcn_ds_read_tr16_b64_v4i16((LAS v4i16_t*)p)); }
constexpr int AT_KS = 0, AT_VS = 27648, AT_WSF = 55296, AT_OST = 56320, AT_ROWB = 144;
constexpr int AT_NU = BATCH * 128 * NKV;
struct AttnPre { v4u kv[3], vv[3]; bf16x8 qr[4]; };
__device__ __forceinline__ void attn_prefetch(AttnPre& P, int u, int tid, int wid, int r32, int hi, const bf16* Q, const bf16* Kb, const bf16* Vb) {
    const int g = u & 3, qb = (u >> 2) & 127, b = u >> 9; const int t0 = qb * 64 - 128; const size_t rowbase = (size_t)b * SEQ;
#pragma unroll
    for (int i = 0; i < 3; ++i) { const int idx = tid + 512 * i, r = idx >> 3, ch = idx & 7, t = t0 + r;
        P.kv[i] = (v4u){0u, 0u, 0u, 0u}; P.vv[i] = (v4u){0u, 0u, 0u, 0u};
        if (t >= 0) { const size_t o_ = blk_off((int)rowbase + t, g * 64 + ch * 8, 256); P.kv[i] = *(const v4u*)(Kb + o_); P.vv[i] = *(const v4u*)(Vb + o_); } }
    const int h = 4 * g + (wid >> 1), tq0 = qb * 64 + 32 * (wid & 1);
#pragma unroll
    for (int d0 = 0; d0 < 4; ++d0) P.qr[d0] = *(const bf16x8*)(Q + blk_off((int)rowbase + tq0 + r32, h * 64 + d0 * 16 + hi * 8, D));
}
__device__ __forceinline__ void attn_prompt_units(Frame& F, const bf16* Q, const bf16* Kb, const bf16* Vb, bf16* O, const float* sinks) {
    const int lane = lane_id_opaque(), wid = F.wave, tid = wid * 64 + lane, r32 = lane & 31, hi = lane >> 5;
    LAS unsigned char* lds = F.lds;
    AttnPre P;
    int u = F.vcu;
    if (u < AT_NU) attn_prefetch(P, u, tid, wid, r32, hi, Q, Kb, Vb);
    for (; u < AT_NU; u += F.G) {
    const int g = u & 3, qb = (u >> 2) & 127, b = u >> 9; const size_t rowbase = (size_t)b * SEQ;
#pragma unroll
    for (int i = 0; i < 3; ++i) { const int idx = tid + 512 * i, r = idx >> 3, ch = idx & 7;
        *(LAS v4u*)(lds + AT_KS + r * AT_ROWB + ch * 16) = P.kv[i]; *(LAS v4u*)(lds + AT_VS + r * AT_ROWB + ch * 16) = P.vv[i]; }
    bf16x8 qr[4];
#pragma unroll
    for (int d0 = 0; d0 < 4; ++d0) qr[d0] = P.qr[d0];
    __syncthreads();
    if (u + F.G < AT_NU) attn_prefetch(P, u + F.G, tid, wid, r32, hi, Q, Kb, Vb);
    const int h = 4 * g + (wid >> 1), s = wid & 1, tq0 = qb * 64 + 32 * s;
    f32x16 p[5];
#pragma unroll
    for (int c = 0; c < 5; ++c) { f32x16 a = {};
#pragma unroll
        for (int d0 = 0; d0 < 4; ++d0) { const bf16x8 kf = *(const LAS bf16x8*)(lds + AT_KS + (32 * s + 32 * c + r32) * AT_ROWB + (d0 * 16 + hi * 8) * 2); a = __builtin_amdgcn_mfma_f32_32x32x16_bf16(kf, qr[d0], a, 0, 0, 0); }
        p[c] = a; }
    const float slope2 = ex2(-0.5f * (float)(h + 1)) * LOG2E, sink2 = sinks[h] * LOG2E;
    int base = r32 - 4 * hi + 128; asm volatile("" : "+v"(base));
    const float sb = slope2 * (float)base; const int kmin = 128 - tq0 - 4 * hi; const bool head = tq0 < 128;
#pragma unroll
    for (int c = 0; c < 5; ++c)
#pragma unroll
        for (int r = 0; r < 16; ++r) { const int kc = 32 * c + (r & 3) + 8 * (r >> 2);
            float x = fmaf(slope2, (float)kc, p[c][r]) - sb;
            if (c == 0) x = (kc >= base - 128) ? x : -1e30f;
            if (c == 4) x = (kc <= base) ? x : -1e30f;
            p[c][r] = x; }
    if (head) {
#pragma unroll
        for (int c = 0; c < 5; ++c)
#pragma unroll
            for (int r = 0; r < 16; ++r) { const int kc = 32 * c + (r & 3) + 8 * (r >> 2); p[c][r] = (kc >= kmin) ? p[c][r] : -1e30f; } }
    float mx = sink2;
#pragma unroll
    for (int c = 0; c < 5; ++c)
#pragma unroll
        for (int r = 0; r < 16; ++r) mx = fmaxf(mx, p[c][r]);
    mx = fmaxf(mx, __shfl_xor(mx, 32));
    float l = 0.f;
#pragma unroll
    for (int c = 0; c < 5; ++c)
#pragma unroll
        for (int r = 0; r < 16; ++r) { const float e = ex2(p[c][r] - mx); p[c][r] = e; l += e; }
    l += __shfl_xor(l, 32); l += ex2(sink2 - mx);
    f32x16 o[2]; o[0] = f32x16{}; o[1] = f32x16{};
    const int vlane = (4 * hi + ((lane & 15) >> 2)) * AT_ROWB + 32 * ((lane >> 4) & 1) + 8 * (lane & 3);
#pragma unroll
    for (int c = 0; c < 5; ++c)
#pragma unroll
        for (int s2 = 0; s2 < 2; ++s2) {
            v4u pw; pw.x = pk2(p[c][8 * s2 + 0], p[c][8 * s2 + 1]); pw.y = pk2(p[c][8 * s2 + 2], p[c][8 * s2 + 3]); pw.z = pk2(p[c][8 * s2 + 4], p[c][8 * s2 + 5]); pw.w = pk2(p[c][8 * s2 + 6], p[c][8 * s2 + 7]);
            const bf16x8 pa = __builtin_bit_cast(bf16x8, pw);
            const int krow0 = 32 * s + 32 * c + 16 * s2;
#pragma unroll
            for (int dh = 0; dh < 2; ++dh) {
                const s16x4 vlo = vtr(lds + AT_VS + krow0 * AT_ROWB + vlane + 64 * dh), vhi = vtr(lds + AT_VS + (krow0 + 8) * AT_ROWB + vlane + 64 * dh);
                const bf16x8 vf = (bf16x8){vlo[0], vlo[1], vlo[2], vlo[3], vhi[0], vhi[1], vhi[2], vhi[3]};
                o[dh] = __builtin_amdgcn_mfma_f32_32x32x16_bf16(pa, vf, o[dh], 0, 0, 0); }
        }
    LAS float* wsf = (LAS float*)(lds + AT_WSF) + wid * 32;
    if (hi == 0) wsf[r32] = 1.0f / l;
    LDS_WAIT(); asm volatile("" ::: "memory");
    LAS unsigned short* stg = (LAS unsigned short*)(lds + AT_OST + wid * 4352);
#pragma unroll
    for (int r = 0; r < 16; ++r) { const int q = crow(r, hi); const float inv = wsf[q];
        stg[q * 68 + r32] = (unsigned short)(pk2(o[0][r] * inv, 0.f) & 0xffffu); stg[q * 68 + 32 + r32] = (unsigned short)(pk2(o[1][r] * inv, 0.f) & 0xffffu); }
    LDS_WAIT(); asm volatile("" ::: "memory");
#pragma unroll
    for (int i = 0; i < 4; ++i) { const int id = lane + 64 * i, row = id >> 3, ch = id & 7;
        const v2u lo = *(const LAS v2u*)(stg + row * 68 + ch * 8), hi2 = *(const LAS v2u*)(stg + row * 68 + ch * 8 + 4);
        *(v4u*)(O + blk_off((int)(rowbase + tq0) + row, h * 64 + ch * 8, D)) = (v4u){lo.x, lo.y, hi2.x, hi2.y}; }
    __syncthreads();
    }
}
__device__ __forceinline__ void attn_sample_task(Frame& F, int b, int g, int t, const bf16* Q, const bf16* Kb, const bf16* Vb, bf16* O, const float* ck, const float* cv, const float* sinks) {
    const int lane = lane_id_opaque();
    LAS float* Qs = (LAS float*)(F.lds + F.wave * 4096); LAS float* Pt = Qs + 256;
#pragma unroll
    for (int i = 0; i < 4; ++i) Qs[i * 64 + lane] = bf2f(Q[blk_off(MP + 4 * b + t, (4 * g + i) * 64 + lane, D)]);
    LDS_WAIT(); asm volatile("" ::: "memory");
    for (int j = 0; j < 3; ++j) { const int si = lane + 64 * j;
        if (si < 132) {
            float kv[64];
            if (si < 128) { const f32x4* kp = (const f32x4*)(ck + ((size_t)(b * 128 + si) * 4 + g) * 64);
#pragma unroll
                for (int e = 0; e < 16; ++e) { const f32x4 v = kp[e]; kv[4 * e] = v.x; kv[4 * e + 1] = v.y; kv[4 * e + 2] = v.z; kv[4 * e + 3] = v.w; } }
            else { const int kr_ = MP + 4 * b + si - 128;
#pragma unroll
                for (int e = 0; e < 8; ++e) { const v4u w = *(const v4u*)(Kb + blk_off(kr_, g * 64 + 8 * e, 256)); kv[8 * e] = bflo(w.x); kv[8 * e + 1] = bfhi(w.x); kv[8 * e + 2] = bflo(w.y); kv[8 * e + 3] = bfhi(w.y); kv[8 * e + 4] = bflo(w.z); kv[8 * e + 5] = bfhi(w.z); kv[8 * e + 6] = bflo(w.w); kv[8 * e + 7] = bfhi(w.w); } }
            const int dist = t - si + 128; const bool valid = dist >= 0 && dist <= 128;
            f32x4 sc;
#pragma unroll
            for (int i = 0; i < 4; ++i) { float dt = 0.f;
#pragma unroll
                for (int e = 0; e < 16; ++e) { const f32x4 qv = *(const LAS f32x4*)(Qs + i * 64 + 4 * e); dt += kv[4 * e] * qv.x + kv[4 * e + 1] * qv.y + kv[4 * e + 2] * qv.z + kv[4 * e + 3] * qv.w; }
                const float slope2 = ex2(-0.5f * (float)(4 * g + i + 1)) * LOG2E;
                sc[i] = valid ? dt - slope2 * (float)dist : -1e30f; }
            *(LAS f32x4*)(Pt + si * 4) = sc;
        }
    }
    LDS_WAIT(); asm volatile("" ::: "memory");
    f32x4 x0 = *(const LAS f32x4*)(Pt + lane * 4), x1 = *(const LAS f32x4*)(Pt + (lane + 64) * 4), x2 = lane < 4 ? *(const LAS f32x4*)(Pt + (lane + 128) * 4) : (f32x4){-1e30f, -1e30f, -1e30f, -1e30f};
    float linv[4];
#pragma unroll
    for (int i = 0; i < 4; ++i) { const float sink2 = sinks[4 * g + i] * LOG2E;
        const float mx = fmaxf(wave_max(fmaxf(fmaxf(x0[i], x1[i]), x2[i])), sink2);
        x0[i] = ex2(x0[i] - mx); x1[i] = ex2(x1[i] - mx); x2[i] = ex2(x2[i] - mx);
        linv[i] = 1.0f / (wave_sum(x0[i] + x1[i] + x2[i]) + ex2(sink2 - mx)); }
    *(LAS f32x4*)(Pt + lane * 4) = x0; *(LAS f32x4*)(Pt + (lane + 64) * 4) = x1; if (lane < 4) *(LAS f32x4*)(Pt + (lane + 128) * 4) = x2;
    LDS_WAIT(); asm volatile("" ::: "memory");
    float o0 = 0.f, o1 = 0.f, o2 = 0.f, o3 = 0.f;
    const float* cvp = cv + ((size_t)(b * 128) * 4 + g) * 64 + lane;
#pragma unroll 1
    for (int s0 = 0; s0 < 128; s0 += 32) {
        float v[32];
#pragma unroll
        for (int k = 0; k < 32; ++k) v[k] = cvp[(size_t)(s0 + k) * 256];
#pragma unroll
        for (int k = 0; k < 32; ++k) { const f32x4 pv = *(const LAS f32x4*)(Pt + (s0 + k) * 4); o0 += pv.x * v[k]; o1 += pv.y * v[k]; o2 += pv.z * v[k]; o3 += pv.w * v[k]; }
    }
#pragma unroll
    for (int k = 0; k < 4; ++k) { const float v = bf2f(Vb[blk_off(MP + 4 * b + k, g * 64 + lane, 256)]); const f32x4 pv = *(const LAS f32x4*)(Pt + (128 + k) * 4); o0 += pv.x * v; o1 += pv.y * v; o2 += pv.z * v; o3 += pv.w * v; }
    { const int orow = MP + 4 * b + t, oc = (4 * g) * 64 + lane;
      O[blk_off(orow, oc, D)] = (bf16)f2bf(o0 * linv[0]); O[blk_off(orow, oc + 64, D)] = (bf16)f2bf(o1 * linv[1]); O[blk_off(orow, oc + 128, D)] = (bf16)f2bf(o2 * linv[2]); O[blk_off(orow, oc + 192, D)] = (bf16)f2bf(o3 * linv[3]); }
    LDS_WAIT(); asm volatile("" ::: "memory");
}
__device__ __forceinline__ void attn_phase(Frame& F) {
    unsigned char* ws = KWS();
    const bf16* Q = (const bf16*)(ws + WS_Q); const bf16* Kb = (const bf16*)(ws + WS_K); const bf16* Vb = (const bf16*)(ws + WS_V); bf16* O = (bf16*)(ws + WS_O);
    for (int task = F.wave * F.G + (int)blockIdx.x; task < DECB * NKV * DECT; task += NWAVES * F.G) attn_sample_task(F, task >> 4, (task >> 2) & 3, task & 3, Q, Kb, Vb, O, KIN(2), KIN(3), KIN(9));
    __syncthreads();
    attn_prompt_units(F, Q, Kb, Vb, O, KIN(9));
}

__device__ __forceinline__ void conv_fixup(Frame& F, int bx) {
    unsigned char* ws = KWS(); const bf16* XBC = (const bf16*)(ws + WS_XBC); bf16* XC = (bf16*)(ws + WS_XC);
    const float* cwp = KIN(12); const float* cbp = KIN(13);
    const int tid = F.wave * 64 + lane_id_opaque(), ri = tid >> 5, chunk = tid & 31;
    pg8::StaticOrder S; S.init(MP, 2048, F.G, bx, WGM_OF(2048, 256));
    pg8::Unit u;
    for (int i = 0; S.next(i, u); ++i) {
        if (ri < 12) { const int row = u.pm * 256 + 64 * (ri / 3) + (ri % 3), t = row & (SEQ - 1), col = (u.pn >> 1) * 256 + 8 * chunk;
            f32x4 x0 = *(const f32x4*)(cbp + col), x1 = *(const f32x4*)(cbp + col + 4);
#pragma unroll
            for (int k = 0; k <= 3; ++k) {
                if (t - k >= 0) { const v4u w = *(const v4u*)(XBC + (size_t)(row - k) * D + col);
                    x0 = x0 + *(const f32x4*)(cwp + (3 - k) * D + col) * (f32x4){bflo(w.x), bfhi(w.x), bflo(w.y), bfhi(w.y)};
                    x1 = x1 + *(const f32x4*)(cwp + (3 - k) * D + col + 4) * (f32x4){bflo(w.z), bfhi(w.z), bflo(w.w), bfhi(w.w)}; } }
            *(v4u*)(XC + blk_off(row, col, D)) = pack8(x0, x1); }
    }
    VM_WAIT(); __syncthreads();
}

constexpr int SCH = 128, NSCH = SEQ / SCH;
__device__ __forceinline__ void scan1_phase(Frame& F) {
    unsigned char* ws = KWS(); const _Float16* LA = (const _Float16*)(ws + WS_LA); const _Float16* BB = (const _Float16*)(ws + WS_BB);
    float* SLA = (float*)(ws + WS_SLA); float* HT = (float*)(ws + WS_HT); float* SUBS = (float*)(ws + WS_SUBS); float* SUBH = (float*)(ws + WS_SUBH);
    const int tid = F.wave * 64 + lane_id_opaque(), q = tid >> 7, cg = tid & 127, d = 8 * cg;
    LAS float* P = (LAS float*)F.lds;
    for (int u = F.vcu; u < BATCH * NSCH; u += F.G) {
        const int row0 = u * SCH + 32 * q;
        float S[8], H[8];
#pragma unroll
        for (int e = 0; e < 8; ++e) { S[e] = 0.f; H[e] = 0.f; }
#define SC1_LOAD(la_, bb_, i0_) do { _Pragma("unroll") for (int r_ = 0; r_ < 4; ++r_) { const unsigned o_ = blk_off(row0 + (i0_) + r_, d, D); la_[r_] = *(const h16x8*)(LA + o_); bb_[r_] = *(const h16x8*)(BB + o_); } } while (0)
#define SC1_FOLD(la_, bb_) do { _Pragma("unroll") for (int r_ = 0; r_ < 4; ++r_) { _Pragma("unroll") for (int e = 0; e < 8; ++e) { const float l = (float)la_[r_][e]; S[e] += l; const float a = ex2(l); \
            H[e] = a * H[e] + __builtin_amdgcn_sqrtf(fmaf(-a, a, 1.0f)) * (float)bb_[r_][e]; } } } while (0)
        { h16x8 laA[4], bbA[4], laB[4], bbB[4];
          SC1_LOAD(laA, bbA, 0);
#pragma unroll 1
          for (int i = 0; i < 32; i += 8) {
              SC1_LOAD(laB, bbB, i + 4); __builtin_amdgcn_sched_barrier(0);
              SC1_FOLD(laA, bbA); __builtin_amdgcn_sched_barrier(0);
              if (i + 8 < 32) SC1_LOAD(laA, bbA, i + 8);
              __builtin_amdgcn_sched_barrier(0);
              SC1_FOLD(laB, bbB); __builtin_amdgcn_sched_barrier(0); } }
#undef SC1_LOAD
#undef SC1_FOLD
        { float* ps = SUBS + (size_t)(u * 4 + q) * D + d; float* ph = SUBH + (size_t)(u * 4 + q) * D + d;
          *(f32x4*)ps = (f32x4){S[0], S[1], S[2], S[3]}; *(f32x4*)(ps + 4) = (f32x4){S[4], S[5], S[6], S[7]}; *(f32x4*)ph = (f32x4){H[0], H[1], H[2], H[3]}; *(f32x4*)(ph + 4) = (f32x4){H[4], H[5], H[6], H[7]}; }
#pragma unroll
        for (int e = 0; e < 8; ++e) { P[(q * 128 + cg) * 16 + e] = S[e]; P[(q * 128 + cg) * 16 + 8 + e] = H[e]; }
        __syncthreads();
        if (q == 0) { float St[8], Ht[8];
#pragma unroll
            for (int e = 0; e < 8; ++e) { St[e] = 0.f; Ht[e] = 0.f; }
#pragma unroll
            for (int w = 0; w < 4; ++w)
#pragma unroll
                for (int e = 0; e < 8; ++e) { const float s2 = P[(w * 128 + cg) * 16 + e], h2 = P[(w * 128 + cg) * 16 + 8 + e]; St[e] += s2; Ht[e] = Ht[e] * ex2(s2) + h2; }
            float* ps = SLA + (size_t)u * D + d; float* ph = HT + (size_t)u * D + d;
            *(f32x4*)ps = (f32x4){St[0], St[1], St[2], St[3]}; *(f32x4*)(ps + 4) = (f32x4){St[4], St[5], St[6], St[7]}; *(f32x4*)ph = (f32x4){Ht[0], Ht[1], Ht[2], Ht[3]}; *(f32x4*)(ph + 4) = (f32x4){Ht[4], Ht[5], Ht[6], Ht[7]}; }
        __syncthreads();
    }
}
__device__ __forceinline__ void scan2_phase(Frame& F) {
    unsigned char* ws = KWS(); const _Float16* LA = (const _Float16*)(ws + WS_LA); const _Float16* BB = (const _Float16*)(ws + WS_BB);
    const bf16* GG = (const bf16*)(ws + WS_GG); bf16* A2 = (bf16*)(ws + WS_XBC);
    const float* SLA = (const float*)(ws + WS_SLA); const float* HT = (const float*)(ws + WS_HT); const float* SUBS = (const float*)(ws + WS_SUBS); const float* SUBH = (const float*)(ws + WS_SUBH);
    const int tid = F.wave * 64 + lane_id_opaque(), q = tid >> 7, cg = tid & 127, d = 8 * cg;
    LAS float* C = (LAS float*)F.lds;
    for (int u = F.vcu; u < BATCH * NSCH + DECB / 4; u += F.G) {
        float h[8]; int row0, nrow;
        if (u < BATCH * NSCH) {
            const int b = u / NSCH, c = u % NSCH;
            {
                float Sp[8], Hp[8];
#pragma unroll
                for (int e = 0; e < 8; ++e) { Sp[e] = 0.f; Hp[e] = 0.f; }
                const int c0 = (c * q) >> 2, c1 = (c * (q + 1)) >> 2;
#pragma unroll 8
                for (int cc = c0; cc < c1; ++cc) { const float* ps = SLA + (size_t)(b * NSCH + cc) * D + d; const float* ph = HT + (size_t)(b * NSCH + cc) * D + d;
                    const f32x4 s0 = *(const f32x4*)ps, s1 = *(const f32x4*)(ps + 4), t0 = *(const f32x4*)ph, t1 = *(const f32x4*)(ph + 4);
#pragma unroll
                    for (int e = 0; e < 4; ++e) { Hp[e] = ex2(s0[e]) * Hp[e] + t0[e]; Hp[4 + e] = ex2(s1[e]) * Hp[4 + e] + t1[e]; Sp[e] += s0[e]; Sp[4 + e] += s1[e]; } }
#pragma unroll
                for (int e = 0; e < 8; ++e) { C[(q * 128 + cg) * 16 + e] = Sp[e]; C[(q * 128 + cg) * 16 + 8 + e] = Hp[e]; }
            }
            __syncthreads();
#pragma unroll
            for (int e = 0; e < 8; ++e) h[e] = 0.f;
#pragma unroll
            for (int w = 0; w < 4; ++w)
#pragma unroll
                for (int e = 0; e < 8; ++e) { const float s2 = C[(w * 128 + cg) * 16 + e], h2 = C[(w * 128 + cg) * 16 + 8 + e]; h[e] = h[e] * ex2(s2) + h2; }
            for (int qq = 0; qq < q; ++qq) { const float* ps = SUBS + (size_t)(u * 4 + qq) * D + d; const float* ph = SUBH + (size_t)(u * 4 + qq) * D + d;
                const f32x4 s0 = *(const f32x4*)ps, s1 = *(const f32x4*)(ps + 4), t0 = *(const f32x4*)ph, t1 = *(const f32x4*)(ph + 4);
#pragma unroll
                for (int e = 0; e < 4; ++e) { h[e] = ex2(s0[e]) * h[e] + t0[e]; h[4 + e] = ex2(s1[e]) * h[4 + e] + t1[e]; } }
            row0 = u * SCH + 32 * q; nrow = 32;
        } else { const int b = (u - BATCH * NSCH) * 4 + q; const float* hp = KIN(5) + (size_t)b * D + d; const f32x4 a0 = *(const f32x4*)hp, a1 = *(const f32x4*)(hp + 4);
#pragma unroll
            for (int e = 0; e < 4; ++e) { h[e] = a0[e]; h[4 + e] = a1[e]; }
            row0 = MP + 4 * b; nrow = 4; __syncthreads(); }
#define SC2_LOAD(la_, bb_, gw_, i0_) do { _Pragma("unroll") for (int r_ = 0; r_ < 4; ++r_) { const unsigned o_ = blk_off(row0 + (i0_) + r_, d, D); la_[r_] = *(const h16x8*)(LA + o_); bb_[r_] = *(const h16x8*)(BB + o_); gw_[r_] = *(const v4u*)(GG + o_); } } while (0)
#define SC2_SCAN(la_, bb_, gw_, i0_) do { _Pragma("unroll") for (int r_ = 0; r_ < 4; ++r_) { const v4u gw = gw_[r_]; \
            const float gg[8] = {bflo(gw.x), bfhi(gw.x), bflo(gw.y), bfhi(gw.y), bflo(gw.z), bfhi(gw.z), bflo(gw.w), bfhi(gw.w)}; float o[8]; \
            _Pragma("unroll") for (int e = 0; e < 8; ++e) { const float a = ex2((float)la_[r_][e]); h[e] = a * h[e] + __builtin_amdgcn_sqrtf(fmaf(-a, a, 1.0f)) * (float)bb_[r_][e]; o[e] = h[e] * gg[e]; } \
            *(v4u*)(A2 + blk_off(row0 + (i0_) + r_, d, D)) = pack8((f32x4){o[0], o[1], o[2], o[3]}, (f32x4){o[4], o[5], o[6], o[7]}); } } while (0)
        { h16x8 laA[4], bbA[4], laB[4], bbB[4]; v4u gwA[4], gwB[4];
          SC2_LOAD(laA, bbA, gwA, 0);
#pragma unroll 1
          for (int i = 0; i < nrow; i += 8) {
              if (i + 4 < nrow) SC2_LOAD(laB, bbB, gwB, i + 4);
              __builtin_amdgcn_sched_barrier(0);
              SC2_SCAN(laA, bbA, gwA, i); __builtin_amdgcn_sched_barrier(0);
              if (i + 4 < nrow) {
                  if (i + 8 < nrow) SC2_LOAD(laA, bbA, gwA, i + 8);
                  __builtin_amdgcn_sched_barrier(0);
                  SC2_SCAN(laB, bbB, gwB, i + 4); __builtin_amdgcn_sched_barrier(0); } } }
#undef SC2_LOAD
#undef SC2_SCAN
        float* nh = nullptr;
        if (u < BATCH * NSCH) { if ((u % NSCH) == NSCH - 1 && q == 3) nh = KOUT() + OFF_NH_P + (size_t)(u / NSCH) * D + d; }
        else nh = KOUT() + OFF_NH_S + (size_t)((u - BATCH * NSCH) * 4 + q) * D + d;
        if (nh) { *(f32x4*)nh = (f32x4){h[0], h[1], h[2], h[3]}; *(f32x4*)(nh + 4) = (f32x4){h[4], h[5], h[6], h[7]}; }
        __syncthreads();
    }
}
__device__ __forceinline__ void final_norm_phase(Frame& F) {
    unsigned char* ws = KWS(); const float* SS = (const float*)(ws + WS_SS); const bf16* XB = (const bf16*)(ws + WS_XB); const float* g = KIN(23); float* out = KOUT();
    const int lane = lane_id_opaque();
    const int gw = F.vcu * NWAVES + F.wave, NGW = F.G * NWAVES;
    f32x4 gv[2][2];
#pragma unroll
    for (int j = 0; j < 2; ++j) { gv[j][0] = *(const f32x4*)(g + 8 * lane + 512 * j); gv[j][1] = *(const f32x4*)(g + 8 * lane + 512 * j + 4); }
    for (int m0 = 2 * gw; m0 < M; m0 += 2 * NGW) {
        float rs0, rs1;
        if (m0 < MP) { rs0 = rstd_of(*(const f32x4*)(SS + (size_t)m0 * 8), *(const f32x4*)(SS + (size_t)m0 * 8 + 4));
            rs1 = rstd_of(*(const f32x4*)(SS + (size_t)(m0 + 1) * 8), *(const f32x4*)(SS + (size_t)(m0 + 1) * 8 + 4)); }
        else { const float* sp = (const float*)(ws + WS_SSS) + (size_t)(m0 - MP) * 16;
            rs0 = rstd_of(*(const f32x4*)sp + *(const f32x4*)(sp + 4), *(const f32x4*)(sp + 8) + *(const f32x4*)(sp + 12));
            rs1 = rstd_of(*(const f32x4*)(sp + 16) + *(const f32x4*)(sp + 20), *(const f32x4*)(sp + 24) + *(const f32x4*)(sp + 28)); }
        v4u w0[2], w1[2];
#pragma unroll
        for (int j = 0; j < 2; ++j) { const int col = 8 * lane + 512 * j; w0[j] = *(const GAS v4u*)(XB + blk_off(m0, col, D)); w1[j] = *(const GAS v4u*)(XB + blk_off(m0 + 1, col, D)); }
#pragma unroll
        for (int j = 0; j < 2; ++j) { const int col = 8 * lane + 512 * j; float* y0 = out + (size_t)m0 * D + col; float* y1 = y0 + D;
            *(GAS f32x4*)y0 = (f32x4){bflo(w0[j].x), bfhi(w0[j].x), bflo(w0[j].y), bfhi(w0[j].y)} * rs0 * gv[j][0]; *(GAS f32x4*)(y0 + 4) = (f32x4){bflo(w0[j].z), bfhi(w0[j].z), bflo(w0[j].w), bfhi(w0[j].w)} * rs0 * gv[j][1];
            *(GAS f32x4*)y1 = (f32x4){bflo(w1[j].x), bfhi(w1[j].x), bflo(w1[j].y), bfhi(w1[j].y)} * rs1 * gv[j][0]; *(GAS f32x4*)(y1 + 4) = (f32x4){bflo(w1[j].z), bfhi(w1[j].z), bflo(w1[j].w), bfhi(w1[j].w)} * rs1 * gv[j][1]; }
    }
}
struct Args { const float* in[24]; float* out; unsigned char* ws; int ph_lo, ph_hi; };
constexpr int N_PHASES = 14;
__global__ void __launch_bounds__(NWAVES * 64, 2) mega_fwd(Args  ) {
    extern __shared__ __attribute__((aligned(16))) unsigned char lds[];
    Frame F;
    F.lds = (LAS unsigned char*)lds; F.MISC = (volatile LAS unsigned*)(F.lds + MISC_OFF);
    { const int tid0 = threadIdx.x; F.wave = __builtin_amdgcn_readfirstlane(tid0 >> 6);
      for (int u = tid0; u < (LDS_BYTES - LDSCTL_OFF) / 4; u += NWAVES * 64) ((LAS unsigned*)(F.lds + LDSCTL_OFF))[u] = 0u; }
    F.G = gridDim.x; { const int bx = blockIdx.x; F.vcu = (F.G % 8 == 0) ? (bx % 8) * (F.G / 8) + bx / 8 : bx; }
    __syncthreads();
    const int lo = karg<int>(208), hi = karg<int>(212);
    const bool use_bar = (hi - lo) > 1;
    XcdBarrier bar; bar.bar = (unsigned*)(KWS() + WS_CTL) + CW_BAR; bar.x = 0; bar.st = nullptr; bar.G = 0; bar.wave = F.wave;
    if (use_bar) bar = xcd_barrier_post((unsigned*)(KWS() + WS_CTL) + CW_BAR, F.MISC + 8, F.wave, (unsigned)F.G);
#define IN(k) (lo <= (k) && (k) < hi)
#define SEAM(k) do { if (IN(k) && IN((k) + 1)) { xcd_barrier(bar); if (PROBE_BAR2) xcd_barrier(bar); } } while (0)
#define WSP(T, off) ((T)(KWS() + (off)))
#ifndef PG_ALIGN
#define PG_ALIGN true
#endif
#ifndef PROBE_BAR2
#define PROBE_BAR2 0
#endif
#ifndef PROBE_MASK
#define PROBE_MASK 0
#endif
#ifndef PG_SP2
#define PG_SP2 true
#endif
#ifndef STAGGER
#define STAGGER 1
#endif
#ifndef PROBE_SKINNY
#define PROBE_SKINNY 0
#endif
#ifndef STAG_KEY
#define STAG_KEY(v) ((v) & 3)
#endif

    const int bx = (int)blockIdx.x;
#define GEMM_BIG(OP, Aoff, lda_, ashift, aelems, Boff, ldb_, K_, N_) \
        { pg8::Gemm g{WSP(const bf16*, Aoff), WSP(const bf16*, Boff), K_, lda_, ldb_, ashift, (aelems) * 32};        pg8::StaticOrder S; S.init(MP, N_, F.G, bx, WGM_OF(N_, K_)); Epi8<OP> E{F.lds}; \
          pg8::gemm_phase<Epi8<OP>, pg8::StaticOrder, (OP::HAS_SS || PG_ALIGN), PG_SP2>(F.lds, F.wave, g, S, E); }
#define SK_C64(OP, N_) ((N_) == D && OP::HAS_SS)
#define GEMM_SKINNY(OP, Aoff, lda_, ashift, aelems, Boff, ldb_, K_, N_, kb_, ke_) \
        { if (PROBE_SK_RES && OP::HAS_SS && (PROBE_SK_RES == 1 || (PROBE_SK_RES == 2) == ((K_) > 1024))) { F.dry = 1; skinny_phase<OP, SK_C64(OP, N_)>(F, WSP(const bf16*, Aoff), lda_, ashift, aelems, WSP(const bf16*, Boff), ldb_, K_, (N_) / 256, kb_, ke_); F.dry = 0; } \
          skinny_phase<OP, SK_C64(OP, N_)>(F, WSP(const bf16*, Aoff), lda_, ashift, aelems, WSP(const bf16*, Boff), ldb_, K_, (N_) / 256, kb_, ke_); \
          if (PROBE_SKINNY && !OP::HAS_SS) skinny_phase<OP, SK_C64(OP, N_)>(F, WSP(const bf16*, Aoff), lda_, ashift, aelems, WSP(const bf16*, Boff), ldb_, K_, (N_) / 256, kb_, ke_); }
#define GEMM_PHASE(OP, Aoff, lda_, ashift, aelems, Boff, ldb_, K_, N_) do { \
        const int nsk_ = ((N_) / 256) * (SK_C64(OP, N_) ? 64 : 32), nw_ = F.vcu < nsk_ ? (nsk_ - F.vcu + F.G - 1) / F.G : 0, nf_ = STAGGER ? (nw_ * STAG_KEY(F.vcu) + 1) / 3 : 0; \
        GEMM_SKINNY(OP, Aoff, lda_, ashift, aelems, Boff, ldb_, K_, N_, 0, nf_) __syncthreads(); \
        GEMM_BIG(OP, Aoff, lda_, ashift, aelems, Boff, ldb_, K_, N_) \
        GEMM_SKINNY(OP, Aoff, lda_, ashift, aelems, Boff, ldb_, K_, N_, nf_, nw_) } while (0)
#define RUNPH(k, stmt) do { if (IN(k)) { stmt; if ((PROBE_MASK >> (k)) & 1) { __syncthreads(); stmt; } } SEAM(k); } while (0)
    RUNPH(0, p0_prologue(F));
    RUNPH(1, GEMM_PHASE(OpQKV, WS_XB, D, 0, 0, WS_WQKV, D, D, NQKV));
    RUNPH(2, attn_phase(F));
    RUNPH(3, GEMM_PHASE(OpRes, WS_O, D, 0, 0, WS_WO, D, D, D));
    RUNPH(4, GEMM_PHASE(OpSwiglu, WS_XB, D, 0, 0, WS_WFI0, D, D, 2 * DFF));
    RUNPH(5, GEMM_PHASE(OpRes, WS_H, DFF, 0, 0, WS_WFO0, DFF, DFF, D));
    RUNPH(6, GEMM_PHASE(OpRecIn, WS_XB, D, 0, 0, WS_WRI, D, D, 2048));
    RUNPH(7, { conv_fixup(F, bx); GEMM_PHASE(OpGates, WS_XC, D, 1, 256, WS_WG, 256, 256, 2048); });
    RUNPH(8, scan1_phase(F));
    RUNPH(9, scan2_phase(F));
    RUNPH(10, GEMM_PHASE(OpRes, WS_XBC, D, 0, 0, WS_WRO, D, D, D));
    RUNPH(11, GEMM_PHASE(OpSwiglu, WS_XB, D, 0, 0, WS_WFI1, D, D, 2 * DFF));
    RUNPH(12, GEMM_PHASE(OpRes, WS_H, DFF, 0, 0, WS_WFO1, DFF, DFF, D));
    if (IN(13)) { final_norm_phase(F); if ((PROBE_MASK >> 13) & 1) final_norm_phase(F); }
#undef IN
#undef SEAM
#undef WSP
}

#ifndef MK_ONE_LAUNCH
#define MK_ONE_LAUNCH 1
#endif
extern "C" void kernel_launch(void* const* d_in, const int* in_sizes, int n_in, void* d_out, int out_size, void* d_ws, size_t ws_size, hipStream_t stream) {
    static int grid = 0;
    if (grid == 0) {
        if (n_in != 24 || ws_size < WS_END) { fprintf(stderr, "kernel_launch: unexpected n_in %d / ws %zu\n", n_in, ws_size); grid = -1; return; }
        int dev = 0, cus = 0, per_cu = 0;
        if (hipGetDevice(&dev) != hipSuccess || hipDeviceGetAttribute(&cus, hipDeviceAttributeMultiprocessorCount, dev) != hipSuccess) { grid = -1; return; }
        if (hipFuncSetAttribute((const void*)mega_fwd, hipFuncAttributeMaxDynamicSharedMemorySize, LDS_BYTES) != hipSuccess) { fprintf(stderr, "kernel_launch: hipFuncSetAttribute failed\n"); grid = -1; return; }
        if (hipOccupancyMaxActiveBlocksPerMultiprocessor(&per_cu, (const void*)mega_fwd, NWAVES * 64, LDS_BYTES) != hipSuccess || per_cu < 1) { fprintf(stderr, "kernel_launch: occupancy query says %d\n", per_cu); (void)hipGetLastError(); grid = -1; return; }
        grid = cus;
    }
    if (grid < 0) return;
    (void)hipMemsetAsync((char*)d_ws + WS_CTL, 0, CTL_ZERO_BYTES, stream);
    Args a{};
    for (int i = 0; i < 24; ++i) a.in[i] = (const float*)d_in[i];
    a.out = (float*)d_out; a.ws = (unsigned char*)d_ws;
#if MK_ONE_LAUNCH
    a.ph_lo = 0; a.ph_hi = N_PHASES;
    hipLaunchKernelGGL(mega_fwd, dim3(grid), dim3(NWAVES * 64), LDS_BYTES, stream, a);
#else
    for (int p = 0; p < N_PHASES; ++p) { a.ph_lo = p; a.ph_hi = p + 1; hipLaunchKernelGGL(mega_fwd, dim3(grid), dim3(NWAVES * 64), LDS_BYTES, stream, a); }
#endif
}
```

Before: 1.645 ms.

## Split grid barriers into arrive/wait and hide weight transposes in barrier shadows

Grid barriers are split into an arrive and a wait step. Weight transposition and the decode KV-cache copy are moved out of the prologue and done incrementally in the gap between arrive and wait, each phase transposing only the weights it needs next. The change also reworks the barrier generation protocol, moves the epilogue first_unit call after the first stage loads, uses vectorised ALiBi bias and softmax sums, software-pipelines conv_fixup loads, simplifies the scan2 carry to a single-wave serial prefix, and uses nontemporal stores. These together aim to cut prologue time and barrier idle time. They add risk in the barrier-correctness changes and put serial work on q==0 in the scan.

```diff
diff --git a/kernel.hip b/kernel.hip
--- a/kernel.hip
+++ b/kernel.hip
@@ -107,15 +107,16 @@
     bf16x8 At[4][2], B0[2][2], B1[2][2];
     const char* cA = g.abase(cur); const char* cB = g.bbase(cur);
     S.a_ready(cur);
-    E.first_unit(cur, wid);
     if constexpr (SP2) {
         PG8_STAGE(PG8_SB(0, 0), cB, voffB); PG8_STAGE(PG8_SB(0, 1), cB + hstepB, voffB); PG8_STAGE(PG8_SA(0, 0), cA, voffA); PG8_STAGE(PG8_SA(0, 1), cA + hstepA, voffA);
+        E.first_unit(cur, wid);
         if (wr == 1) PG8_BAR;
         PG8_WAIT_V(2); PG8_BAR;
         PG8_STAGE(PG8_SB(1, 0), cB + kstepB, voffB); PG8_STAGE(PG8_SA(1, 0), cA + kstep, voffA); PG8_STAGE(PG8_SB(1, 1), cB + hstepB + kstepB, voffB);
         PG8_WAIT_V(6); PG8_BAR;
     } else {
         PG8_STAGE(PG8_SB(0, 0), cB, voffB); PG8_STAGE(PG8_SA(0, 0), cA, voffA); PG8_STAGE(PG8_SB(0, 1), cB + hstepB, voffB); PG8_STAGE(PG8_SA(0, 1), cA + hstepA, voffA);
+        E.first_unit(cur, wid);
         if (wr == 1) PG8_BAR;
         PG8_WAIT_V(4); PG8_BAR;
         PG8_STAGE(PG8_SB(1, 0), cB + kstepB, voffB); PG8_STAGE(PG8_SA(1, 0), cA + kstep, voffA); PG8_STAGE(PG8_SB(1, 1), cB + hstepB + kstepB, voffB);
@@ -325,16 +326,45 @@
             asm volatile("s_waitcnt vmcnt(0)" ::: "memory");
             const unsigned og = xb_add(&bar[XB_TOP], 1u);
             const unsigned tg = og / nx;
-            if (og + 1u == (tg + 1u) * nx) xb_add(&bar[XB_TOPGEN], 1u);
-            else XB_SPIN(xb_ld(&bar[XB_TOPGEN]) == tg, bar);
+            if (og + 1u != (tg + 1u) * nx) XB_SPIN(xb_ld(&bar[XB_TOP]) < (tg + 1u) * nx, bar);
             __builtin_amdgcn_fence(__ATOMIC_ACQUIRE, "agent");
-            xb_add(&bar[XB_XGEN(b.x)], 1u);
             asm volatile("s_waitcnt vmcnt(0)" ::: "memory");
         } else {
-            XB_SPIN(xb_ld(&bar[XB_XGEN(b.x)]) == gen, bar);
+            XB_SPIN(xb_ld(&bar[XB_TOP]) < (gen + 1u) * nx, bar);
             __builtin_amdgcn_fence(__ATOMIC_ACQUIRE, "agent");
             asm volatile("s_waitcnt vmcnt(0)" ::: "memory");
         }
+    }
+    __syncthreads();
+}
+
+__device__ __forceinline__ void xcd_arrive(const XcdBarrier& b) {
+    asm volatile("s_waitcnt vmcnt(0)" ::: "memory");
+    __syncthreads();
+    if (XB_T0(b)) {
+        unsigned* bar = b.bar;
+        __builtin_amdgcn_s_waitcnt(0);
+        unsigned nloc = b.st[0], nx = b.st[1];
+        if (nloc == 0u) { xcd_barrier_complete(bar, b.x, b.G, nloc, nx); b.st[0] = nloc; b.st[1] = nx; }
+        const unsigned old = xb_add(&bar[XB_XSUB(b.x)], 1u);
+        const unsigned gen = old / nloc;
+        if (old + 1u == (gen + 1u) * nloc) {
+            __builtin_amdgcn_fence(__ATOMIC_RELEASE, "agent");
+            asm volatile("s_waitcnt vmcnt(0)" ::: "memory");
+            (void)xb_add(&bar[XB_TOP], 1u);
+        }
+        b.st[2] = gen; b.st[3] = ((old - gen * nloc) * 2u < nloc) ? 1u : 0u;
+    }
+}
+__device__ __forceinline__ void xcd_wait(const XcdBarrier& b) {
+    asm volatile("s_waitcnt vmcnt(0)" ::: "memory");
+    __syncthreads();
+    if (XB_T0(b)) {
+        const unsigned gen = b.st[2];
+        asm volatile("buffer_inv sc1" ::: "memory");
+        const unsigned nx = b.st[1];
+        XB_SPIN(xb_ld(&b.bar[XB_TOP]) < (gen + 1u) * nx, b.bar);
+        asm volatile("s_waitcnt vmcnt(0)" ::: "memory");
     }
     __syncthreads();
 }
@@ -349,6 +379,8 @@
     LAS unsigned char* lds;
     volatile LAS unsigned* MISC;
     int wave, vcu, G, dry;
+    int cck;
+    int wk;
 };
 
 __device__ __forceinline__ int rowmap(int mode, int moff, int n) {
@@ -372,26 +404,34 @@
         *(GAS v4u*)(WT + ((size_t)(wr_ >> 4) * (ldt >> 5) + (wk_ >> 5)) * 512 + (wr_ & 15) * 32 + (wk_ & 31)) = o; }
     LDS_WAIT(); asm volatile("" ::: "memory");
 }
-__device__ __forceinline__ void p0_prologue(Frame& F) {
+constexpr int I_QKV = 16 * 48, I_O = 16 * 32, I_FI = 16 * 176, I_FO = 44 * 32, I_RI = 16 * 64, I_G = 4 * 8, I_RO = 16 * 32;
+constexpr int IT0 = 0, IT1 = I_QKV, IT2 = IT1 + I_O + I_FI, IT3 = IT2 + I_FO + I_RI + 8 * I_G + I_RO, IT4 = IT3 + I_FI + I_FO;
+__device__ __forceinline__ void tr_dispatch(unsigned char* ws, LAS float* scr, int r, int lane) {
+    if (r < I_QKV) { tr_item(KIN(7), NQKV, NQKV, KIN(6), (bf16*)(ws + WS_WQKV), D, 0, 0, scr, r, lane); return; } r -= I_QKV;
+    if (r < I_O) { tr_item(KIN(8), D, D, nullptr, (bf16*)(ws + WS_WO), D, 0, 0, scr, r, lane); return; } r -= I_O;
+    if (r < I_FI) { tr_item(KIN(21), 2 * DFF, 2 * DFF, KIN(20), (bf16*)(ws + WS_WFI0), D, 1, 0, scr, r, lane); return; } r -= I_FI;
+    if (r < I_FO) { tr_item(KIN(22), D, D, nullptr, (bf16*)(ws + WS_WFO0), DFF, 0, 0, scr, r, lane); return; } r -= I_FO;
+    if (r < I_RI) { tr_item(KIN(11), 2048, 2048, KIN(10), (bf16*)(ws + WS_WRI), D, 0, 0, scr, r, lane); return; } r -= I_RI;
+    if (r < 8 * I_G) { const int q = r / I_G, blk = q >> 1, ig = q & 1;
+        tr_item((ig ? KIN(16) : KIN(14)) + (size_t)blk * 65536, 256, 256, nullptr, (bf16*)(ws + WS_WG), 256, 2, 512 * blk + 128 * ig, scr, r % I_G, lane); return; } r -= 8 * I_G;
+    if (r < I_RO) { tr_item(KIN(19), D, D, nullptr, (bf16*)(ws + WS_WRO), D, 0, 0, scr, r, lane); return; } r -= I_RO;
+    if (r < I_FI) { tr_item(KIN(21) + (size_t)D * 2 * DFF, 2 * DFF, 2 * DFF, KIN(20) + D, (bf16*)(ws + WS_WFI1), D, 1, 0, scr, r, lane); return; } r -= I_FI;
+    tr_item(KIN(22) + (size_t)DFF * D, D, D, nullptr, (bf16*)(ws + WS_WFO1), DFF, 0, 0, scr, r, lane);
+}
+__device__ __forceinline__ int tr_count(const Frame& F, int lo, int hi) { const int gw = F.vcu * NWAVES + F.wave, NGW = F.G * NWAVES; return hi - lo > gw ? (hi - lo - gw + NGW - 1) / NGW : 0; }
+__device__ __forceinline__ void tr_range(Frame& F, int lo, int kb, int ke) {
+    if (kb >= ke) return;
     LAS float* scr = (LAS float*)(F.lds + F.wave * 16384);
     const int lane = lane_id_opaque();
     const int gw = F.vcu * NWAVES + F.wave, NGW = F.G * NWAVES;
-    constexpr int I_QKV = 16 * 48, I_O = 16 * 32, I_FI = 16 * 176, I_FO = 44 * 32, I_RI = 16 * 64, I_G = 4 * 8, I_RO = 16 * 32;
-    constexpr int NITEMS = I_QKV + I_O + 2 * I_FI + 2 * I_FO + I_RI + 8 * I_G + I_RO;
     unsigned char* ws = KWS();
-    for (int it = gw; it < NITEMS; it += NGW) {
-        int r = it;
-        if (r < I_QKV) { tr_item(KIN(7), NQKV, NQKV, KIN(6), (bf16*)(ws + WS_WQKV), D, 0, 0, scr, r, lane); continue; } r -= I_QKV;
-        if (r < I_O) { tr_item(KIN(8), D, D, nullptr, (bf16*)(ws + WS_WO), D, 0, 0, scr, r, lane); continue; } r -= I_O;
-        if (r < I_FI) { tr_item(KIN(21), 2 * DFF, 2 * DFF, KIN(20), (bf16*)(ws + WS_WFI0), D, 1, 0, scr, r, lane); continue; } r -= I_FI;
-        if (r < I_FI) { tr_item(KIN(21) + (size_t)D * 2 * DFF, 2 * DFF, 2 * DFF, KIN(20) + D, (bf16*)(ws + WS_WFI1), D, 1, 0, scr, r, lane); continue; } r -= I_FI;
-        if (r < I_FO) { tr_item(KIN(22), D, D, nullptr, (bf16*)(ws + WS_WFO0), DFF, 0, 0, scr, r, lane); continue; } r -= I_FO;
-        if (r < I_FO) { tr_item(KIN(22) + (size_t)DFF * D, D, D, nullptr, (bf16*)(ws + WS_WFO1), DFF, 0, 0, scr, r, lane); continue; } r -= I_FO;
-        if (r < I_RI) { tr_item(KIN(11), 2048, 2048, KIN(10), (bf16*)(ws + WS_WRI), D, 0, 0, scr, r, lane); continue; } r -= I_RI;
-        if (r < 8 * I_G) { const int q = r / I_G, blk = q >> 1, ig = q & 1;
-            tr_item((ig ? KIN(16) : KIN(14)) + (size_t)blk * 65536, 256, 256, nullptr, (bf16*)(ws + WS_WG), 256, 2, 512 * blk + 128 * ig, scr, r % I_G, lane); continue; } r -= 8 * I_G;
-        tr_item(KIN(19), D, D, nullptr, (bf16*)(ws + WS_WRO), D, 0, 0, scr, r, lane);
-    }
+    for (int k = kb; k < ke; ++k) tr_dispatch(ws, scr, lo + gw + k * NGW, lane);
+}
+__device__ __forceinline__ void p0_prologue(Frame& F) {
+    const int lane = lane_id_opaque();
+    const int gw = F.vcu * NWAVES + F.wave, NGW = F.G * NWAVES;
+    unsigned char* ws = KWS();
+    tr_range(F, IT0, 0, tr_count(F, IT0, IT1));
     bf16* XB = (bf16*)(ws + WS_XB); float* SS = (float*)(ws + WS_SS);
     for (int m0 = 2 * gw; m0 < M; m0 += 2 * NGW) {
         const int m1 = m0 + 1;
@@ -416,20 +456,22 @@
         } else if (lane < 8) {
             *(GAS f32x4*)((float*)(ws + WS_SSS) + (size_t)(m0 - MP) * 16 + 4 * lane) = (f32x4){lane == 0 ? s0 : (lane == 4 ? s1 : 0.f), 0.f, 0.f, 0.f}; }
     }
-    {
-        const int gt = gw * 64 + lane, NGT = NGW * 64; constexpr int PER_B = 31744 / 4;
-        constexpr int TOT = 2 * DECB * PER_B;
-        for (int i0 = gt; i0 < TOT; i0 += 4 * NGT) {
-            f32x4 val[4]; float* dst[4];
-#pragma unroll
-            for (int q = 0; q < 4; ++q) { const int i = i0 + q * NGT; const int ic = i < TOT ? i : i0;
-                const int which = ic / (DECB * PER_B), r = ic % (DECB * PER_B), b = r / PER_B, e = r % PER_B;
-                const float* src = (which ? KIN(3) : KIN(2)) + (size_t)b * 32768 + 1024 + (size_t)e * 4;
-                dst[q] = KOUT() + (which ? OFF_NV_S : OFF_NK_S) + (size_t)b * 32768 + (size_t)e * 4;
-                val[q] = *(const GAS f32x4*)src; }
-#pragma unroll
-            for (int q = 0; q < 4; ++q) if (i0 + q * NGT < TOT) *(GAS f32x4*)dst[q] = val[q];
-        }
+}
+constexpr int CC_PER_B = 31744 / 4, CC_TOT = 2 * DECB * CC_PER_B, CC_NC = CC_TOT / 256;
+static_assert(CC_TOT % 256 == 0, "cache copy chunks");
+__device__ __forceinline__ void cache_chunk_step(Frame& F) {
+    const int lane = lane_id_opaque();
+    const int c = F.vcu * NWAVES + F.wave + F.cck * (F.G * NWAVES);
+    if (c < CC_NC) {
+        f32x4 val[4]; float* dst[4];
+#pragma unroll
+        for (int q = 0; q < 4; ++q) { const int i = c * 256 + q * 64 + lane;
+            const int which = i / (DECB * CC_PER_B), r = i % (DECB * CC_PER_B), b = r / CC_PER_B, e = r % CC_PER_B;
+            const float* src = (which ? KIN(3) : KIN(2)) + (size_t)b * 32768 + 1024 + (size_t)e * 4;
+            dst[q] = KOUT() + (which ? OFF_NV_S : OFF_NK_S) + (size_t)b * 32768 + (size_t)e * 4;
+            val[q] = *(const GAS f32x4*)src; }
+#pragma unroll
+        for (int q = 0; q < 4; ++q) *(GAS f32x4*)dst[q] = val[q];
     }
 }
 
@@ -446,7 +488,7 @@
 #else
 typedef unsigned char* rsrc_t;
 __device__ __forceinline__ rsrc_t ws_rsrc(unsigned char* ws) { return ws; }
-__device__ __forceinline__ void st16_wt(rsrc_t r, size_t byte_off, v4u v) { *(v4u*)(r + byte_off) = v; }
+__device__ __forceinline__ void st16_wt(rsrc_t r, size_t byte_off, v4u v) { __builtin_nontemporal_store(v, (v4u*)(r + byte_off)); }
 #endif
 struct NoPre {};
 struct OpQKV { static constexpr bool CUSTOM = false, PAIRED = false, NEEDS_RSTD = true, HAS_SS = false, WANTS_MSQ = false; typedef NoPre Pre;
@@ -775,14 +817,15 @@
     const float slope2 = ex2(-0.5f * (float)(h + 1)) * LOG2E, sink2 = sinks[h] * LOG2E;
     int base = r32 - 4 * hi + 128; asm volatile("" : "+v"(base));
     const float sb = slope2 * (float)base; const int kmin = 128 - tq0 - 4 * hi; const bool head = tq0 < 128;
-#pragma unroll
-    for (int c = 0; c < 5; ++c)
+    f32x16 tb;
+#pragma unroll
+    for (int r = 0; r < 16; ++r) tb[r] = fmaf(slope2, (float)((r & 3) + 8 * (r >> 2)), -sb);
+#pragma unroll
+    for (int c = 0; c < 5; ++c) { p[c] = p[c] + (tb + slope2 * (32.0f * (float)c));
 #pragma unroll
         for (int r = 0; r < 16; ++r) { const int kc = 32 * c + (r & 3) + 8 * (r >> 2);
-            float x = fmaf(slope2, (float)kc, p[c][r]) - sb;
-            if (c == 0) x = (kc >= base - 128) ? x : -1e30f;
-            if (c == 4) x = (kc <= base) ? x : -1e30f;
-            p[c][r] = x; }
+            if (c == 0) p[c][r] = (kc >= base - 128) ? p[c][r] : -1e30f;
+            if (c == 4) p[c][r] = (kc <= base) ? p[c][r] : -1e30f; } }
     if (head) {
 #pragma unroll
         for (int c = 0; c < 5; ++c)
@@ -794,11 +837,13 @@
 #pragma unroll
         for (int r = 0; r < 16; ++r) mx = fmaxf(mx, p[c][r]);
     mx = fmaxf(mx, __shfl_xor(mx, 32));
-    float l = 0.f;
-#pragma unroll
-    for (int c = 0; c < 5; ++c)
-#pragma unroll
-        for (int r = 0; r < 16; ++r) { const float e = ex2(p[c][r] - mx); p[c][r] = e; l += e; }
+    f32x16 lv = f32x16{};
+#pragma unroll
+    for (int c = 0; c < 5; ++c) { f32x16 d = p[c] - mx;
+#pragma unroll
+        for (int r = 0; r < 16; ++r) d[r] = ex2(d[r]);
+        p[c] = d; lv = lv + d; }
+    float l = ((lv[0] + lv[1]) + (lv[2] + lv[3])) + ((lv[4] + lv[5]) + (lv[6] + lv[7])) + (((lv[8] + lv[9]) + (lv[10] + lv[11])) + ((lv[12] + lv[13]) + (lv[14] + lv[15])));
     l += __shfl_xor(l, 32); l += ex2(sink2 - mx);
     f32x16 o[2]; o[0] = f32x16{}; o[1] = f32x16{};
     const int vlane = (4 * hi + ((lane & 15) >> 2)) * AT_ROWB + 32 * ((lane >> 4) & 1) + 8 * (lane & 3);
@@ -826,7 +871,7 @@
 #pragma unroll
     for (int i = 0; i < 4; ++i) { const int id = lane + 64 * i, row = id >> 3, ch = id & 7;
         const v2u lo = *(const LAS v2u*)(stg + row * 68 + ch * 8), hi2 = *(const LAS v2u*)(stg + row * 68 + ch * 8 + 4);
-        *(v4u*)(O + blk_off((int)(rowbase + tq0) + row, h * 64 + ch * 8, D)) = (v4u){lo.x, lo.y, hi2.x, hi2.y}; }
+        __builtin_nontemporal_store((v4u){lo.x, lo.y, hi2.x, hi2.y}, (v4u*)(O + blk_off((int)(rowbase + tq0) + row, h * 64 + ch * 8, D))); }
     __syncthreads();
     }
 }
@@ -895,17 +940,30 @@
     const float* cwp = KIN(12); const float* cbp = KIN(13);
     const int tid = F.wave * 64 + lane_id_opaque(), ri = tid >> 5, chunk = tid & 31;
     pg8::StaticOrder S; S.init(MP, 2048, F.G, bx, WGM_OF(2048, 256));
-    pg8::Unit u;
-    for (int i = 0; S.next(i, u); ++i) {
-        if (ri < 12) { const int row = u.pm * 256 + 64 * (ri / 3) + (ri % 3), t = row & (SEQ - 1), col = (u.pn >> 1) * 256 + 8 * chunk;
-            f32x4 x0 = *(const f32x4*)(cbp + col), x1 = *(const f32x4*)(cbp + col + 4);
-#pragma unroll
-            for (int k = 0; k <= 3; ++k) {
-                if (t - k >= 0) { const v4u w = *(const v4u*)(XBC + (size_t)(row - k) * D + col);
-                    x0 = x0 + *(const f32x4*)(cwp + (3 - k) * D + col) * (f32x4){bflo(w.x), bfhi(w.x), bflo(w.y), bfhi(w.y)};
-                    x1 = x1 + *(const f32x4*)(cwp + (3 - k) * D + col + 4) * (f32x4){bflo(w.z), bfhi(w.z), bflo(w.w), bfhi(w.w)}; } }
-            *(v4u*)(XC + blk_off(row, col, D)) = pack8(x0, x1); }
-    }
+#define CF_LOAD(u_, xw_, wv_, cbv_) do { const int row_ = (u_).pm * 256 + 64 * (ri / 3) + (ri % 3), t_ = row_ & (SEQ - 1), col_ = ((u_).pn >> 1) * 256 + 8 * chunk; \
+        cbv_[0] = *(const f32x4*)(cbp + col_); cbv_[1] = *(const f32x4*)(cbp + col_ + 4); \
+        _Pragma("unroll") for (int k = 0; k <= 3; ++k) { xw_[k] = (v4u){0u, 0u, 0u, 0u}; if (t_ - k >= 0) xw_[k] = *(const v4u*)(XBC + (size_t)(row_ - k) * D + col_); \
+            wv_[k][0] = *(const f32x4*)(cwp + (3 - k) * D + col_); wv_[k][1] = *(const f32x4*)(cwp + (3 - k) * D + col_ + 4); } } while (0)
+#define CF_DO(u_, xw_, wv_, cbv_) do { const int row_ = (u_).pm * 256 + 64 * (ri / 3) + (ri % 3), col_ = ((u_).pn >> 1) * 256 + 8 * chunk; f32x4 x0 = cbv_[0], x1 = cbv_[1]; \
+        _Pragma("unroll") for (int k = 0; k <= 3; ++k) { const v4u w = xw_[k];        \
+            x0 = x0 + wv_[k][0] * (f32x4){bflo(w.x), bfhi(w.x), bflo(w.y), bfhi(w.y)}; x1 = x1 + wv_[k][1] * (f32x4){bflo(w.z), bfhi(w.z), bflo(w.w), bfhi(w.w)}; } \
+        *(v4u*)(XC + blk_off(row_, col_, D)) = pack8(x0, x1); } while (0)
+    if (ri < 12) {
+        pg8::Unit ua, ub; v4u xA[4], xB[4]; f32x4 wA[4][2], wB[4][2], cA[2], cB[2];
+        bool ha = S.next(0, ua);
+        if (ha) CF_LOAD(ua, xA, wA, cA);
+        for (int i = 0; ha; i += 2) {
+            const bool hb = S.next(i + 1, ub);
+            if (hb) CF_LOAD(ub, xB, wB, cB);
+            CF_DO(ua, xA, wA, cA);
+            if (!hb) break;
+            ha = S.next(i + 2, ua);
+            if (ha) CF_LOAD(ua, xA, wA, cA);
+            CF_DO(ub, xB, wB, cB);
+        }
+    }
+#undef CF_LOAD
+#undef CF_DO
     VM_WAIT(); __syncthreads();
 }
 
@@ -961,26 +1019,20 @@
         float h[8]; int row0, nrow;
         if (u < BATCH * NSCH) {
             const int b = u / NSCH, c = u % NSCH;
-            {
-                float Sp[8], Hp[8];
-#pragma unroll
-                for (int e = 0; e < 8; ++e) { Sp[e] = 0.f; Hp[e] = 0.f; }
-                const int c0 = (c * q) >> 2, c1 = (c * (q + 1)) >> 2;
-#pragma unroll 8
-                for (int cc = c0; cc < c1; ++cc) { const float* ps = SLA + (size_t)(b * NSCH + cc) * D + d; const float* ph = HT + (size_t)(b * NSCH + cc) * D + d;
+            if (q == 0) {
+#pragma unroll
+                for (int e = 0; e < 8; ++e) h[e] = 0.f;
+#pragma unroll 4
+                for (int cc = 0; cc < c; ++cc) { const float* ps = SLA + (size_t)(b * NSCH + cc) * D + d; const float* ph = HT + (size_t)(b * NSCH + cc) * D + d;
                     const f32x4 s0 = *(const f32x4*)ps, s1 = *(const f32x4*)(ps + 4), t0 = *(const f32x4*)ph, t1 = *(const f32x4*)(ph + 4);
 #pragma unroll
-                    for (int e = 0; e < 4; ++e) { Hp[e] = ex2(s0[e]) * Hp[e] + t0[e]; Hp[4 + e] = ex2(s1[e]) * Hp[4 + e] + t1[e]; Sp[e] += s0[e]; Sp[4 + e] += s1[e]; } }
-#pragma unroll
-                for (int e = 0; e < 8; ++e) { C[(q * 128 + cg) * 16 + e] = Sp[e]; C[(q * 128 + cg) * 16 + 8 + e] = Hp[e]; }
+                    for (int e = 0; e < 4; ++e) { h[e] = ex2(s0[e]) * h[e] + t0[e]; h[4 + e] = ex2(s1[e]) * h[4 + e] + t1[e]; } }
+#pragma unroll
+                for (int e = 0; e < 8; ++e) C[cg * 8 + e] = h[e];
             }
             __syncthreads();
 #pragma unroll
-            for (int e = 0; e < 8; ++e) h[e] = 0.f;
-#pragma unroll
-            for (int w = 0; w < 4; ++w)
-#pragma unroll
-                for (int e = 0; e < 8; ++e) { const float s2 = C[(w * 128 + cg) * 16 + e], h2 = C[(w * 128 + cg) * 16 + 8 + e]; h[e] = h[e] * ex2(s2) + h2; }
+            for (int e = 0; e < 8; ++e) h[e] = C[cg * 8 + e];
             for (int qq = 0; qq < q; ++qq) { const float* ps = SUBS + (size_t)(u * 4 + qq) * D + d; const float* ph = SUBH + (size_t)(u * 4 + qq) * D + d;
                 const f32x4 s0 = *(const f32x4*)ps, s1 = *(const f32x4*)(ps + 4), t0 = *(const f32x4*)ph, t1 = *(const f32x4*)(ph + 4);
 #pragma unroll
@@ -1038,6 +1090,16 @@
             *(GAS f32x4*)y1 = (f32x4){bflo(w1[j].x), bfhi(w1[j].x), bflo(w1[j].y), bfhi(w1[j].y)} * rs1 * gv[j][0]; *(GAS f32x4*)(y1 + 4) = (f32x4){bflo(w1[j].z), bfhi(w1[j].z), bflo(w1[j].w), bfhi(w1[j].w)} * rs1 * gv[j][1]; }
     }
 }
+__device__ __forceinline__ void shadow_step(Frame& F, const bool early, const int mandw, const bool fin) {
+    const int gw = F.vcu * NWAVES + F.wave, NGW = F.G * NWAVES, NW = IT4 - IT1;
+    const int ktot = NW > gw ? (NW - gw + NGW - 1) / NGW : 0, kmand = mandw > gw ? (mandw - gw + NGW - 1) / NGW : 0;
+    int kend = kmand; if (early) { kend = F.wk + 2 > kmand ? F.wk + 2 : kmand; } if (kend > ktot) kend = ktot;
+    const bool spare = early && F.wk >= ktot;
+    if (F.wk < kend) { LAS float* scr = (LAS float*)(F.lds + F.wave * 16384); const int lane = lane_id_opaque(); unsigned char* ws = KWS();
+        for (; F.wk < kend; ++F.wk) tr_dispatch(ws, scr, IT1 + gw + F.wk * NGW, lane); }
+    if (fin) { while (F.cck * NGW < CC_NC) { cache_chunk_step(F); ++F.cck; } }
+    else if (spare && F.cck * NGW < CC_NC) { cache_chunk_step(F); ++F.cck; }
+}
 struct Args { const float* in[24]; float* out; unsigned char* ws; int ph_lo, ph_hi; };
 constexpr int N_PHASES = 14;
 __global__ void __launch_bounds__(NWAVES * 64, 2) mega_fwd(Args  ) {
@@ -1047,6 +1109,7 @@
     { const int tid0 = threadIdx.x; F.wave = __builtin_amdgcn_readfirstlane(tid0 >> 6);
       for (int u = tid0; u < (LDS_BYTES - LDSCTL_OFF) / 4; u += NWAVES * 64) ((LAS unsigned*)(F.lds + LDSCTL_OFF))[u] = 0u; }
     F.G = gridDim.x; { const int bx = blockIdx.x; F.vcu = (F.G % 8 == 0) ? (bx % 8) * (F.G / 8) + bx / 8 : bx; }
+    F.cck = 0; F.wk = 0; F.dry = 0;
     __syncthreads();
     const int lo = karg<int>(208), hi = karg<int>(212);
     const bool use_bar = (hi - lo) > 1;
@@ -1054,6 +1117,8 @@
     if (use_bar) bar = xcd_barrier_post((unsigned*)(KWS() + WS_CTL) + CW_BAR, F.MISC + 8, F.wave, (unsigned)F.G);
 #define IN(k) (lo <= (k) && (k) < hi)
 #define SEAM(k) do { if (IN(k) && IN((k) + 1)) { xcd_barrier(bar); if (PROBE_BAR2) xcd_barrier(bar); } } while (0)
+#define SEAM_SHADOW(k, lo_, hi_) do { if (IN(k) && IN((k) + 1)) { xcd_arrive(bar); tr_range(F, lo_, 0, tr_count(F, lo_, hi_)); xcd_wait(bar); } else if (IN(k)) { tr_range(F, lo_, 0, tr_count(F, lo_, hi_)); } } while (0)
+#define RUNPH_S(k, stmt, lo_, hi_) do { if (IN(k)) { stmt; } SEAM_SHADOW(k, lo_, hi_); } while (0)
 #define WSP(T, off) ((T)(KWS() + (off)))
 #ifndef PG_ALIGN
 #define PG_ALIGN true
@@ -1092,19 +1157,22 @@
         GEMM_BIG(OP, Aoff, lda_, ashift, aelems, Boff, ldb_, K_, N_) \
         GEMM_SKINNY(OP, Aoff, lda_, ashift, aelems, Boff, ldb_, K_, N_, nf_, nw_) } while (0)
 #define RUNPH(k, stmt) do { if (IN(k)) { stmt; if ((PROBE_MASK >> (k)) & 1) { __syncthreads(); stmt; } } SEAM(k); } while (0)
-    RUNPH(0, p0_prologue(F));
-    RUNPH(1, GEMM_PHASE(OpQKV, WS_XB, D, 0, 0, WS_WQKV, D, D, NQKV));
-    RUNPH(2, attn_phase(F));
-    RUNPH(3, GEMM_PHASE(OpRes, WS_O, D, 0, 0, WS_WO, D, D, D));
-    RUNPH(4, GEMM_PHASE(OpSwiglu, WS_XB, D, 0, 0, WS_WFI0, D, D, 2 * DFF));
-    RUNPH(5, GEMM_PHASE(OpRes, WS_H, DFF, 0, 0, WS_WFO0, DFF, DFF, D));
-    RUNPH(6, GEMM_PHASE(OpRecIn, WS_XB, D, 0, 0, WS_WRI, D, D, 2048));
-    RUNPH(7, { conv_fixup(F, bx); GEMM_PHASE(OpGates, WS_XC, D, 1, 256, WS_WG, 256, 256, 2048); });
-    RUNPH(8, scan1_phase(F));
-    RUNPH(9, scan2_phase(F));
-    RUNPH(10, GEMM_PHASE(OpRes, WS_XBC, D, 0, 0, WS_WRO, D, D, D));
-    RUNPH(11, GEMM_PHASE(OpSwiglu, WS_XB, D, 0, 0, WS_WFI1, D, D, 2 * DFF));
-    RUNPH(12, GEMM_PHASE(OpRes, WS_H, DFF, 0, 0, WS_WFO1, DFF, DFF, D));
+#define MANDW(k) ((k) < 1 ? 0 : (k) < 2 ? I_O : (k) < 3 ? I_O + I_FI : (k) < 4 ? I_O + I_FI + I_FO : (k) < 5 ? I_O + I_FI + I_FO + I_RI : (k) < 8 ? I_O + I_FI + I_FO + I_RI + 8 * I_G : \
+                  (k) < 9 ? I_O + I_FI + I_FO + I_RI + 8 * I_G + I_RO : (k) < 10 ? I_O + 2 * I_FI + I_FO + I_RI + 8 * I_G + I_RO : (IT4 - IT1))
+#define RUNPH_C(k, stmt, FIN) do { if (IN(k)) { stmt; } if (IN(k) && IN((k) + 1)) { xcd_arrive(bar); __syncthreads(); shadow_step(F, bar.st[3] != 0u, MANDW(k), FIN); xcd_wait(bar); } } while (0)
+    RUNPH_C(0, p0_prologue(F), false);
+    RUNPH_C(1, GEMM_PHASE(OpQKV, WS_XB, D, 0, 0, WS_WQKV, D, D, NQKV), false);
+    RUNPH_C(2, attn_phase(F), false);
+    RUNPH_C(3, GEMM_PHASE(OpRes, WS_O, D, 0, 0, WS_WO, D, D, D), false);
+    RUNPH_C(4, GEMM_PHASE(OpSwiglu, WS_XB, D, 0, 0, WS_WFI0, D, D, 2 * DFF), false);
+    RUNPH_C(5, GEMM_PHASE(OpRes, WS_H, DFF, 0, 0, WS_WFO0, DFF, DFF, D), false);
+    RUNPH_C(6, GEMM_PHASE(OpRecIn, WS_XB, D, 0, 0, WS_WRI, D, D, 2048), false);
+    RUNPH_C(7, { conv_fixup(F, bx); GEMM_PHASE(OpGates, WS_XC, D, 1, 256, WS_WG, 256, 256, 2048); }, false);
+    RUNPH_C(8, scan1_phase(F), false);
+    RUNPH_C(9, scan2_phase(F), false);
+    RUNPH_C(10, GEMM_PHASE(OpRes, WS_XBC, D, 0, 0, WS_WRO, D, D, D), false);
+    RUNPH_C(11, GEMM_PHASE(OpSwiglu, WS_XB, D, 0, 0, WS_WFI1, D, D, 2 * DFF), false);
+    RUNPH_C(12, GEMM_PHASE(OpRes, WS_H, DFF, 0, 0, WS_WFO1, DFF, DFF, D), true);
     if (IN(13)) { final_norm_phase(F); if ((PROBE_MASK >> 13) & 1) final_norm_phase(F); }
 #undef IN
 #undef SEAM
```

Result: faster. 1.568 ms, median of 2 (-4.7%).
